# Performance work log

Measured on AMD Instinct MI355X. Metric: run time of the kernel, lower is better.

The kernel has to match this reference:

```python
import math
import jax, jax.numpy as jnp
from jax import lax


D_MODEL = 1024
BATCH = 8
SEQ = 4096
DEPTH = 2

SSM_GROUP = 16
N_GROUPS = D_MODEL // SSM_GROUP
SSM_STATE = 64
DT_MIN = 1e-3
DT_MAX = 1e-1
N_HEADS = 8
QK_NOPE = 128
QK_ROPE = 64
V_HEAD = 128
Q_LORA = 384
KV_LORA = 256
ROPE_THETA = 10000.0
Q_BLOCK = 128
SM_SCALE = (QK_NOPE + QK_ROPE) ** -0.5
NEG_INF = -1e30
D_FF = 4 * D_MODEL
N_A_LAYERS = DEPTH // 2
N_B_LAYERS = DEPTH - N_A_LAYERS
DN_ALPHA = (2 * DEPTH) ** 0.25
DN_BETA = (8 * DEPTH) ** -0.25
LN_EPS = 1e-5
RMS_EPS = 1e-6


def layer_norm(x, g, b):
    xf = x.astype(jnp.float32)
    mu = jnp.mean(xf, axis=-1, keepdims=True)
    var = jnp.mean(jnp.square(xf - mu), axis=-1, keepdims=True)
    y = (xf - mu) * lax.rsqrt(var + LN_EPS) * g.astype(jnp.float32) + b.astype(jnp.float32)
    return y.astype(x.dtype)


def rms_norm(x, g):
    xf = x.astype(jnp.float32)
    y = xf * lax.rsqrt(jnp.mean(jnp.square(xf), axis=-1, keepdims=True) + RMS_EPS) * g.astype(jnp.float32)
    return y.astype(x.dtype)


def rope_tables(positions):
    half = QK_ROPE // 2
    inv_freq = ROPE_THETA ** (-jnp.arange(half, dtype=jnp.float32) / half)
    ang = positions.astype(jnp.float32)[..., None] * inv_freq
    return jnp.cos(ang), jnp.sin(ang)


def apply_rope(x, cos, sin):
    x1, x2 = jnp.split(x.astype(jnp.float32), 2, axis=-1)
    return jnp.concatenate([x1 * cos - x2 * sin, x1 * sin + x2 * cos], axis=-1).astype(x.dtype)


def _complex_linear_combine(left, right):
    ar_l, ai_l, hr_l, hi_l = left
    ar_r, ai_r, hr_r, hi_r = right
    return (ar_r * ar_l - ai_r * ai_l,
            ar_r * ai_l + ai_r * ar_l,
            ar_r * hr_l - ai_r * hi_l + hr_r,
            ar_r * hi_l + ai_r * hr_l + hi_r)


def s5_mixer(x, lam_re, lam_im, log_dt, b_re, b_im, c_re, c_im, d_skip, w_glu, w_out):
    f32 = jnp.float32
    bsz, seq, _ = x.shape
    u = x.astype(f32).reshape(bsz, seq, N_GROUPS, SSM_GROUP)
    lr = lam_re.astype(f32)
    li = lam_im.astype(f32)
    dt = jnp.exp(log_dt.astype(f32))[:, None]
    mag = jnp.exp(lr * dt)
    a_re = mag * jnp.cos(li * dt)
    a_im = mag * jnp.sin(li * dt)
    inv_den = 1.0 / (lr * lr + li * li)
    coef_re = ((a_re - 1.0) * lr + a_im * li) * inv_den
    coef_im = (a_im * lr - (a_re - 1.0) * li) * inv_den
    br = b_re.astype(f32)
    bi = b_im.astype(f32)
    bb_re = coef_re[..., None] * br - coef_im[..., None] * bi
    bb_im = coef_re[..., None] * bi + coef_im[..., None] * br
    bu_re = jnp.einsum('bsgc,gpc->bsgp', u, bb_re)
    bu_im = jnp.einsum('bsgc,gpc->bsgp', u, bb_im)
    shape_a = (1, seq, N_GROUPS, SSM_STATE)
    a_re_t = jnp.broadcast_to(a_re, shape_a)
    a_im_t = jnp.broadcast_to(a_im, shape_a)
    _, _, h_re, h_im = lax.associative_scan(
        _complex_linear_combine, (a_re_t, a_im_t, bu_re, bu_im), axis=1)
    y = (jnp.einsum('bsgp,gcp->bsgc', h_re, c_re.astype(f32))
         - jnp.einsum('bsgp,gcp->bsgc', h_im, c_im.astype(f32)))
    y = y + d_skip.astype(f32).reshape(N_GROUPS, SSM_GROUP) * u
    y = jax.nn.gelu(y.reshape(bsz, seq, D_MODEL)).astype(x.dtype)
    val, gate = jnp.split(y @ w_glu, 2, axis=-1)
    return (val * jax.nn.sigmoid(gate)) @ w_out


def mla_shared_kv(h, kv_w_a, kv_norm_g, kv_w_b, cos, sin):
    bsz, seq, _ = h.shape
    c_kv, k_rope = jnp.split(h @ kv_w_a, [KV_LORA], axis=-1)
    c_kv = rms_norm(c_kv, kv_norm_g)
    k_rope = apply_rope(k_rope, cos, sin)
    kv = (c_kv @ kv_w_b).reshape(bsz, seq, N_HEADS, QK_NOPE + V_HEAD)
    k_nope, v = jnp.split(kv, [QK_NOPE], axis=-1)
    return k_nope, k_rope, v


def mla_mixer(h, q_w_a, q_norm_g, q_w_b, w_o, k_nope, k_rope, v, cos, sin):
    bsz, seq, _ = h.shape
    c_q = rms_norm(h @ q_w_a, q_norm_g)
    q = (c_q @ q_w_b).reshape(bsz, seq, N_HEADS, QK_NOPE + QK_ROPE)
    q_nope, q_rope = jnp.split(q, [QK_NOPE], axis=-1)
    q_rope = apply_rope(q_rope, cos[:, :, None, :], sin[:, :, None, :])
    n_blocks = seq // Q_BLOCK

    def to_blocks(t):
        return t.reshape(bsz, n_blocks, Q_BLOCK, *t.shape[2:]).swapaxes(0, 1)

    key_pos = jnp.arange(seq)

    def attend_block(args):
        blk, qn, qr = args
        s = (jnp.einsum('bqhd,bkhd->bhqk', qn, k_nope, preferred_element_type=jnp.float32)
             + jnp.einsum('bqhr,bkr->bhqk', qr, k_rope, preferred_element_type=jnp.float32)) * SM_SCALE
        q_pos = blk * Q_BLOCK + jnp.arange(Q_BLOCK)
        s = jnp.where(key_pos[None, :] <= q_pos[:, None], s, NEG_INF)
        p = jax.nn.softmax(s, axis=-1).astype(v.dtype)
        return jnp.einsum('bhqk,bkhd->bqhd', p, v)

    o = lax.map(attend_block, (jnp.arange(n_blocks), to_blocks(q_nope), to_blocks(q_rope)))
    o = o.swapaxes(0, 1).reshape(bsz, seq, N_HEADS * V_HEAD)
    return o @ w_o


def sq_relu_mlp(h, w1, w2):
    return jnp.square(jax.nn.relu(h @ w1)) @ w2


def setup_inputs(seed: int = 0) -> dict:
    key = jax.random.key(seed)
    k = jax.random.split(key, 24)
    f32 = jnp.float32

    def nrm(i, shape, scale):
        return jax.random.normal(k[i], shape, f32) * scale

    n_idx = jnp.arange(SSM_STATE, dtype=f32)
    return {
        'x': nrm(0, (BATCH, SEQ, D_MODEL), 1.0),
        'positions': jnp.broadcast_to(jnp.arange(SEQ, dtype=jnp.int32), (BATCH, SEQ)),
        'ln_mix_g': 1.0 + nrm(1, (DEPTH, D_MODEL), 0.02),
        'ln_mix_b': nrm(2, (DEPTH, D_MODEL), 0.02),
        'ln_ffn_g': 1.0 + nrm(3, (DEPTH, D_MODEL), 0.02),
        'ln_ffn_b': nrm(4, (DEPTH, D_MODEL), 0.02),
        'w_ff1': nrm(5, (DEPTH, D_MODEL, D_FF), D_MODEL ** -0.5),
        'w_ff2': nrm(6, (DEPTH, D_FF, D_MODEL), D_FF ** -0.5 * DN_BETA),
        'ssm_lam_re': -0.5 + nrm(7, (N_A_LAYERS, N_GROUPS, SSM_STATE), 0.01),
        'ssm_lam_im': math.pi * n_idx + nrm(8, (N_A_LAYERS, N_GROUPS, SSM_STATE), 0.01),
        'ssm_log_dt': jax.random.uniform(k[9], (N_A_LAYERS, N_GROUPS), f32, math.log(DT_MIN), math.log(DT_MAX)),
        'ssm_b_re': nrm(10, (N_A_LAYERS, N_GROUPS, SSM_STATE, SSM_GROUP), (2 * SSM_GROUP) ** -0.5),
        'ssm_b_im': nrm(11, (N_A_LAYERS, N_GROUPS, SSM_STATE, SSM_GROUP), (2 * SSM_GROUP) ** -0.5),
        'ssm_c_re': nrm(12, (N_A_LAYERS, N_GROUPS, SSM_GROUP, SSM_STATE), SSM_STATE ** -0.5),
        'ssm_c_im': nrm(13, (N_A_LAYERS, N_GROUPS, SSM_GROUP, SSM_STATE), SSM_STATE ** -0.5),
        'ssm_d': nrm(14, (N_A_LAYERS, D_MODEL), 1.0),
        'ssm_w_glu': nrm(15, (N_A_LAYERS, D_MODEL, 2 * D_MODEL), D_MODEL ** -0.5),
        'ssm_w_out': nrm(16, (N_A_LAYERS, D_MODEL, D_MODEL), D_MODEL ** -0.5 * DN_BETA),
        'kv_w_a': nrm(17, (D_MODEL, KV_LORA + QK_ROPE), D_MODEL ** -0.5),
        'kv_norm_g': 1.0 + nrm(18, (KV_LORA,), 0.02),
        'kv_w_b': nrm(19, (KV_LORA, N_HEADS * (QK_NOPE + V_HEAD)), KV_LORA ** -0.5),
        'q_w_a': nrm(20, (N_B_LAYERS, D_MODEL, Q_LORA), D_MODEL ** -0.5),
        'q_norm_g': 1.0 + nrm(21, (N_B_LAYERS, Q_LORA), 0.02),
        'q_w_b': nrm(22, (N_B_LAYERS, Q_LORA, N_HEADS * (QK_NOPE + QK_ROPE)), Q_LORA ** -0.5),
        'attn_w_o': nrm(23, (N_B_LAYERS, N_HEADS * V_HEAD, D_MODEL), (N_HEADS * V_HEAD) ** -0.5 * DN_BETA),
    }


def reference(x, positions, ln_mix_g, ln_mix_b, ln_ffn_g, ln_ffn_b, w_ff1, w_ff2,
              ssm_lam_re, ssm_lam_im, ssm_log_dt, ssm_b_re, ssm_b_im, ssm_c_re, ssm_c_im,
              ssm_d, ssm_w_glu, ssm_w_out, kv_w_a, kv_norm_g, kv_w_b,
              q_w_a, q_norm_g, q_w_b, attn_w_o):
    cos, sin = rope_tables(positions)
    h = x
    k_nope = k_rope = v = None
    for layer in range(DEPTH):
        if layer < N_A_LAYERS:
            i = layer
            mix = s5_mixer(h, ssm_lam_re[i], ssm_lam_im[i], ssm_log_dt[i], ssm_b_re[i], ssm_b_im[i],
                           ssm_c_re[i], ssm_c_im[i], ssm_d[i], ssm_w_glu[i], ssm_w_out[i])
        else:
            if layer == N_A_LAYERS:
                k_nope, k_rope, v = mla_shared_kv(h, kv_w_a, kv_norm_g, kv_w_b, cos, sin)
            j = layer - N_A_LAYERS
            mix = mla_mixer(h, q_w_a[j], q_norm_g[j], q_w_b[j], attn_w_o[j], k_nope, k_rope, v, cos, sin)
        h = layer_norm(DN_ALPHA * h + mix, ln_mix_g[layer], ln_mix_b[layer])
        h = layer_norm(DN_ALPHA * h + sq_relu_mlp(h, w_ff1[layer], w_ff2[layer]), ln_ffn_g[layer], ln_ffn_b[layer])
    return h
```

## Files before the change

kernel.hip:

```cpp
#include <hip/hip_runtime.h>
#include <hip/hip_bf16.h>
#include <hip/hip_cooperative_groups.h>
#include <cstdio>
#include <cstdint>
namespace cg = cooperative_groups;

namespace pg8 {
#define PG8_LAS __attribute__((address_space(3)))
typedef unsigned short bf16_t;
typedef short bf16x8 __attribute__((ext_vector_type(8)));
typedef float f32x4 __attribute__((ext_vector_type(4)));
typedef float f32x2 __attribute__((ext_vector_type(2)));
typedef unsigned u32x4 __attribute__((ext_vector_type(4)));
constexpr int BM = 256, BK = 64, HALF = 128, HTB = HALF * BK * 2, STAGE_BYTES = 8 * HTB, NXCD = 8, WGM = 8;

__host__ __device__ __forceinline__ int lds_byte(int r, int c) { const int st = (r >> 4) * 2 + (c >> 5), rr = r & 15, cc = c & 31, ob = rr * 64 + cc * 2; return st * 1024 + (ob ^ (((ob >> 9) & 1) << 5)); }
__host__ __device__ __forceinline__ void stage_rc(int b, int& R, int& C) { const int st = b / 1024, sb = b % 1024, swz = sb ^ (((sb >> 9) & 1) << 5); R = (st >> 1) * 16 + swz / 64; C = (st & 1) * 32 + (swz % 64) / 2; }
__host__ __device__ __forceinline__ int perm32(int rho) { const int n = rho >> 4, i = rho & 15; return 8 * (i >> 2) + 4 * n + (i & 3); }

struct Unit { int pm, pn; };
struct Gemm { const bf16_t* A; const bf16_t* Bt; int K, lda, ldb; unsigned tstepA, tstepB; };

struct StaticOrder {
    int nM, nN, nwg, G, c;
    __device__ void init(int M, int N, int G_, int c_) { nM = M / BM; nN = N / BM; nwg = nM * nN; G = G_; c = c_; }
    __device__ bool next(int i, Unit& u) const {
        const long L = (long)i * G + c; if (L >= nwg) return false;
        int wgid = (int)L; { const int q = nwg / NXCD, r = nwg % NXCD, xcd = wgid % NXCD, off = wgid / NXCD; wgid = (xcd < r ? xcd * (q + 1) : r * (q + 1) + (xcd - r) * q) + off; }
        const int nig = WGM * nN, gid = wgid / nig, fm = gid * WGM, gsz = (nM - fm) < WGM ? (nM - fm) : WGM;
        u.pm = fm + ((wgid % nig) % gsz); u.pn = (wgid % nig) / gsz; return true;
    }
};
struct BatchOrder {
    int nwg, G, c, mper, nper;
    __device__ void init(int ngroups, int mper_, int nper_, int G_, int c_) { mper = mper_; nper = nper_; nwg = ngroups * mper_ * nper_; G = G_; c = c_; }
    __device__ bool next(int i, Unit& u) const {
        const int L = i * G + c; if (L >= nwg) return false;
        const int per = mper * nper, g = L / per, r = L % per;
        u.pm = g * mper + r / nper; u.pn = g * nper + r % nper; return true;
    }
};

__device__ __forceinline__ unsigned cvt_pk_bf16(float lo, float hi) { unsigned r; asm volatile("v_cvt_pk_bf16_f32 %0, %1, %2" : "=v"(r) : "v"(lo), "v"(hi)); return r; }

typedef f32x4 Acc[2][2][4][2];

template <class Epi, class Sched, bool ALIGN_EPI>
__device__ __forceinline__ void gemm_phase(PG8_LAS unsigned char* lds, const Gemm g, const Sched& S, const Epi& E) {
    int tid_ = threadIdx.x; asm volatile("" : "+v"(tid_));
    const int tid = tid_, wid = __builtin_amdgcn_readfirstlane(tid >> 6), lane = tid & 63, wr = wid >> 2, wc = wid & 3, fr = lane & 15, fq = lane >> 4;
    const int K = g.K, nt = K / BK;
    unsigned voffA[2], voffB[2];
#pragma unroll
    for (int i = 0; i < 2; ++i) { int R, C; stage_rc(tid * 16 + i * 8192, R, C); const int Rb = Epi::PERM ? ((R & ~31) + perm32(R & 31)) : R;
        voffA[i] = (unsigned)(R * g.lda + C) * 2u; voffB[i] = (unsigned)(Rb * g.ldb + C) * 2u; }
    const size_t kstep = (size_t)(BK * 2);
    const size_t hstepA = (size_t)HALF * g.lda * 2, hstepB = (size_t)HALF * g.ldb * 2;
    const unsigned ldsw = (unsigned)wid * 1024u;
    const int aoff = lds_byte(wr * 64 + fr, fq * 8), boff = lds_byte(wc * 32 + fr, fq * 8);
#define PG8_SA(b, h) (((b) * 2 + (h)) * HTB)
#define PG8_SB(b, h) ((4 + (b) * 2 + (h)) * HTB)
#define PG8_STAGE(bufoff, gbase, voff) do { _Pragma("unroll") for (int _i = 0; _i < 2; ++_i) \
        __builtin_amdgcn_global_load_lds((const unsigned*)((const char*)(gbase) + (voff)[_i]), (PG8_LAS unsigned*)(lds + (bufoff) + ldsw + _i * 8192), 16, 0, 0); } while (0)
#define PG8_LDA(dst, b, h) do { _Pragma("unroll") for (int m = 0; m < 4; ++m) _Pragma("unroll") for (int k = 0; k < 2; ++k) dst[m][k] = *(const PG8_LAS bf16x8*)(lds + PG8_SA(b, h) + aoff + m * 2048 + k * 1024); } while (0)
#define PG8_LDB(dst, b, h) do { _Pragma("unroll") for (int n = 0; n < 2; ++n) _Pragma("unroll") for (int k = 0; k < 2; ++k) dst[n][k] = *(const PG8_LAS bf16x8*)(lds + PG8_SB(b, h) + boff + n * 2048 + k * 1024); } while (0)
#define PG8_MMA(ai, bj, At, Bt) do { __builtin_amdgcn_s_setprio(1); _Pragma("unroll") for (int m = 0; m < 4; ++m) _Pragma("unroll") for (int n = 0; n < 2; ++n) _Pragma("unroll") for (int k = 0; k < 2; ++k) \
        acc[ai][bj][m][n] = __builtin_amdgcn_mfma_f32_16x16x32_bf16(Bt[n][k], At[m][k], acc[ai][bj][m][n], 0, 0, 0); __builtin_amdgcn_s_setprio(0); } while (0)
#define PG8_WAIT_V(n) asm volatile("s_waitcnt vmcnt(" #n ")" ::: "memory")
#define PG8_WAIT_L(n) asm volatile("s_waitcnt lgkmcnt(" #n ")" ::: "memory")
#define PG8_BAR __builtin_amdgcn_s_barrier()
#define PG8_SCHED __builtin_amdgcn_sched_barrier(0)
    Unit cur, nxt; int ui = 0;
    if (!S.next(0, cur)) return;
    Acc acc;
#pragma unroll
    for (int a = 0; a < 2; ++a)
#pragma unroll
        for (int b = 0; b < 2; ++b)
#pragma unroll
            for (int m = 0; m < 4; ++m)
#pragma unroll
                for (int n = 0; n < 2; ++n) acc[a][b][m][n] = (f32x4){0.f, 0.f, 0.f, 0.f};
    bf16x8 At[4][2], B0[2][2], B1[2][2];
    const char* cA = (const char*)g.A + (size_t)cur.pm * g.tstepA; const char* cB = (const char*)g.Bt + (size_t)cur.pn * g.tstepB;
    PG8_STAGE(PG8_SB(0, 0), cB, voffB); PG8_STAGE(PG8_SB(0, 1), cB + hstepB, voffB); PG8_STAGE(PG8_SA(0, 0), cA, voffA); PG8_STAGE(PG8_SA(0, 1), cA + hstepA, voffA);
    if (wr == 1) PG8_BAR;
    PG8_WAIT_V(2); PG8_BAR;
    PG8_STAGE(PG8_SB(1, 0), cB + kstep, voffB); PG8_STAGE(PG8_SA(1, 0), cA + kstep, voffA); PG8_STAGE(PG8_SB(1, 1), cB + hstepB + kstep, voffB);
    PG8_WAIT_V(6); PG8_BAR;
    for (;;) {
        const bool has_next = S.next(ui + 1, nxt);
        const char* nA = has_next ? (const char*)g.A + (size_t)nxt.pm * g.tstepA : cA; const char* nB = has_next ? (const char*)g.Bt + (size_t)nxt.pn * g.tstepB : cB;
#pragma nounroll
        for (int t = 0; t < nt; t += 2) {
            const bool last = (t == nt - 2);
            const char* a1 = cA + (size_t)(t + 1) * kstep;
            const char* a2 = last ? nA : cA + (size_t)(t + 2) * kstep; const char* b2 = last ? nB : cB + (size_t)(t + 2) * kstep;
            const char* a3 = a2 + kstep; const char* b3 = b2 + kstep;
            PG8_LDB(B0, 0, 0); PG8_LDB(B1, 0, 1); PG8_SCHED; PG8_LDA(At, 0, 0); PG8_STAGE(PG8_SA(1, 1), a1 + hstepA, voffA);
            PG8_WAIT_V(8); PG8_WAIT_L(0); PG8_BAR; PG8_MMA(0, 0, At, B0); PG8_MMA(0, 1, At, B1); PG8_BAR; PG8_SCHED;
            PG8_LDA(At, 0, 1); PG8_STAGE(PG8_SB(0, 0), b2, voffB); PG8_STAGE(PG8_SB(0, 1), b2 + hstepB, voffB); PG8_STAGE(PG8_SA(0, 0), a2, voffA);
            PG8_WAIT_V(8); PG8_WAIT_L(0); PG8_BAR; PG8_MMA(1, 0, At, B0); PG8_MMA(1, 1, At, B1); PG8_BAR; PG8_SCHED;
            PG8_LDB(B0, 1, 0); PG8_LDB(B1, 1, 1); PG8_SCHED; PG8_LDA(At, 1, 0); PG8_STAGE(PG8_SA(0, 1), a2 + hstepA, voffA);
            PG8_WAIT_V(8); PG8_WAIT_L(0); PG8_BAR; PG8_MMA(0, 0, At, B0); PG8_MMA(0, 1, At, B1); PG8_BAR; PG8_SCHED;
            PG8_LDA(At, 1, 1); PG8_STAGE(PG8_SB(1, 0), b3, voffB); PG8_STAGE(PG8_SB(1, 1), b3 + hstepB, voffB); PG8_STAGE(PG8_SA(1, 0), a3, voffA);
            PG8_WAIT_V(8); PG8_WAIT_L(0); PG8_BAR; PG8_MMA(1, 0, At, B0); PG8_MMA(1, 1, At, B1); PG8_BAR; PG8_SCHED;
        }
        if constexpr (ALIGN_EPI) { if (wr == 0) PG8_BAR; }
        E(acc, cur, wr, wc, fr, fq);
        if (!has_next) break;
#pragma unroll
        for (int a = 0; a < 2; ++a)
#pragma unroll
            for (int b = 0; b < 2; ++b)
#pragma unroll
                for (int m = 0; m < 4; ++m)
#pragma unroll
                    for (int n = 0; n < 2; ++n) acc[a][b][m][n] = (f32x4){0.f, 0.f, 0.f, 0.f};
        cur = nxt; cA = nA; cB = nB; ++ui;
        if constexpr (ALIGN_EPI) { if (wr == 1) PG8_BAR; }
    }
    PG8_WAIT_V(0);
    if constexpr (!ALIGN_EPI) { if (wr == 0) PG8_BAR; }
    PG8_BAR;
#undef PG8_SA
#undef PG8_SB
#undef PG8_STAGE
#undef PG8_LDA
#undef PG8_LDB
#undef PG8_MMA
#undef PG8_WAIT_V
#undef PG8_WAIT_L
#undef PG8_BAR
#undef PG8_SCHED
}

__device__ __forceinline__ u32x4 pack8(f32x4 a, f32x4 b) { u32x4 w; w.x = cvt_pk_bf16(a[0], a[1]); w.y = cvt_pk_bf16(a[2], a[3]); w.z = cvt_pk_bf16(b[0], b[1]); w.w = cvt_pk_bf16(b[2], b[3]); return w; }

template <int ACT  > struct EpiBf16 {
    static constexpr bool PERM = true;
    bf16_t* O; int ldc; int gs;
    __device__ __forceinline__ void operator()(const Acc& acc, const Unit& u, int wr, int wc, int fr, int fq) const {
        const int row0 = u.pm * BM + wr * 64 + fr, col0 = u.pn * 2 * gs + wc * 32 + 8 * fq;
#pragma unroll
        for (int ai = 0; ai < 2; ++ai)
#pragma unroll
            for (int m = 0; m < 4; ++m) { bf16_t* rowp = O + (size_t)(row0 + ai * HALF + m * 16) * ldc + col0;
#pragma unroll
                for (int bj = 0; bj < 2; ++bj) { f32x4 v0 = acc[ai][bj][m][0], v1 = acc[ai][bj][m][1];
                    if (ACT == 1) { v0 = __builtin_elementwise_max(v0, (f32x4){0.f, 0.f, 0.f, 0.f}); v1 = __builtin_elementwise_max(v1, (f32x4){0.f, 0.f, 0.f, 0.f}); v0 = v0 * v0; v1 = v1 * v1; }
                    *(u32x4*)(rowp + bj * gs) = pack8(v0, v1); } }
    }
};
struct EpiGlu {
    static constexpr bool PERM = true;
    bf16_t* O; int ldc;
    __device__ __forceinline__ void operator()(const Acc& acc, const Unit& u, int wr, int wc, int fr, int fq) const {
        const int row0 = u.pm * BM + wr * 64 + fr, col0 = u.pn * HALF + wc * 32 + 8 * fq;
#pragma unroll
        for (int ai = 0; ai < 2; ++ai)
#pragma unroll
            for (int m = 0; m < 4; ++m) { bf16_t* rowp = O + (size_t)(row0 + ai * HALF + m * 16) * ldc + col0;
                f32x4 o[2];
#pragma unroll
                for (int n = 0; n < 2; ++n) { const f32x4 v = acc[ai][0][m][n], gt = acc[ai][1][m][n];
#pragma unroll
                    for (int j = 0; j < 4; ++j) o[n][j] = v[j] * __builtin_amdgcn_rcpf(1.0f + __expf(-gt[j])); }
                *(u32x4*)rowp = pack8(o[0], o[1]); }
    }
};
struct EpiRes {
    static constexpr bool PERM = false;
    const float* base; float* R; int ldc; float alpha;
    __device__ __forceinline__ void operator()(const Acc& acc, const Unit& u, int wr, int wc, int fr, int fq) const {
        const int row0 = u.pm * BM + wr * 64 + fr, col0 = u.pn * BM + wc * 32 + 4 * fq;
#pragma unroll
        for (int ai = 0; ai < 2; ++ai)
#pragma unroll
            for (int m = 0; m < 4; ++m) { const size_t off = (size_t)(row0 + ai * HALF + m * 16) * ldc + col0;
                f32x4 bs[2][2];
#pragma unroll
                for (int bj = 0; bj < 2; ++bj)
#pragma unroll
                    for (int n = 0; n < 2; ++n) bs[bj][n] = *(const f32x4*)(base + off + bj * HALF + n * 16);
#pragma unroll
                for (int bj = 0; bj < 2; ++bj)
#pragma unroll
                    for (int n = 0; n < 2; ++n) *(f32x4*)(R + off + bj * HALF + n * 16) = bs[bj][n] * alpha + acc[ai][bj][m][n];
                asm volatile("" ::: "memory"); }
    }
};
struct EpiF32 {
    static constexpr bool PERM = false;
    float* O; int ldc;
    __device__ __forceinline__ void operator()(const Acc& acc, const Unit& u, int wr, int wc, int fr, int fq) const {
        const int row0 = u.pm * BM + wr * 64 + fr, col0 = u.pn * BM + wc * 32 + 4 * fq;
#pragma unroll
        for (int ai = 0; ai < 2; ++ai)
#pragma unroll
            for (int m = 0; m < 4; ++m) { const size_t off = (size_t)(row0 + ai * HALF + m * 16) * ldc + col0;
#pragma unroll
                for (int bj = 0; bj < 2; ++bj)
#pragma unroll
                    for (int n = 0; n < 2; ++n) *(f32x4*)(O + off + bj * HALF + n * 16) = acc[ai][bj][m][n]; }
    }
};
struct EpiS1 {
    static constexpr bool PERM = false;
    float* E;
    __device__ __forceinline__ void operator()(const Acc& acc, const Unit& u, int wr, int wc, int fr, int fq) const {
        const int row0 = u.pm * BM + wr * 64 + fr, col0 = wc * 32 + 4 * fq;
#pragma unroll
        for (int ai = 0; ai < 2; ++ai)
#pragma unroll
            for (int m = 0; m < 4; ++m) { const size_t off = (size_t)(row0 + ai * HALF + m * 16) * 128 + col0;
#pragma unroll
                for (int n = 0; n < 2; ++n) *(f32x4*)(E + off + n * 16) = acc[ai][0][m][n]; }
    }
};
struct EpiS3 {
    static constexpr bool PERM = true;
    bf16_t* Y;
    __device__ __forceinline__ void operator()(const Acc& acc, const Unit& u, int wr, int wc, int fr, int fq) const {
        const int g = u.pm >> 2, rloc = (u.pm & 3) * BM + wr * 64 + fr;
        const int co0 = 8 * (fq & 1);
#pragma unroll
        for (int ai = 0; ai < 2; ++ai)
#pragma unroll
            for (int m = 0; m < 4; ++m) { const int r = rloc + ai * HALF + m * 16;
#pragma unroll
                for (int bj = 0; bj < 2; ++bj) { const int t = 16 * (u.pn & 1) + 8 * bj + 2 * wc + (fq >> 1);
                    f32x4 o[2];
#pragma unroll
                    for (int n = 0; n < 2; ++n)
#pragma unroll
                        for (int j = 0; j < 4; ++j) { const float v = acc[ai][bj][m][n][j]; const float z = 1.5957691216f * (v + 0.044715f * v * v * v);
                            o[n][j] = v * __builtin_amdgcn_rcpf(1.0f + __expf(-z)); }
                    *(u32x4*)(Y + ((size_t)r * 32 + t) * 1024 + g * 16 + co0) = pack8(o[0], o[1]); } }
    }
};
struct EpiQ {
    static constexpr bool PERM = true;
    bf16_t* Q; const float* CS;
    __device__ __forceinline__ void operator()(const Acc& acc, const Unit& u, int wr, int wc, int fr, int fq) const {
        const int row0 = u.pm * BM + wr * 64 + fr;
        const int h = u.pn * 4 + wc, i0 = 8 * fq;
#pragma unroll
        for (int ai = 0; ai < 2; ++ai)
#pragma unroll
            for (int m = 0; m < 4; ++m) { const int row = row0 + ai * HALF + m * 16;
                f32x4 o1[2], o2[2];
#pragma unroll
                for (int n = 0; n < 2; ++n) { const f32x4 cs = *(const f32x4*)(CS + (size_t)row * 64 + i0 + 4 * n), sn = *(const f32x4*)(CS + (size_t)row * 64 + 32 + i0 + 4 * n);
                    const f32x4 x1 = acc[ai][0][m][n], x2 = acc[ai][1][m][n];
                    o1[n] = x1 * cs - x2 * sn; o2[n] = x1 * sn + x2 * cs; }
                bf16_t* qp = Q + (size_t)row * 1536 + h * 192 + 128 + i0;
                *(u32x4*)qp = pack8(o1[0], o1[1]); *(u32x4*)(qp + 32) = pack8(o2[0], o2[1]);
                asm volatile("" ::: "memory"); }
    }
};
}

namespace att {
using bf16 = __hip_bfloat16;
typedef short bf16x8 __attribute__((ext_vector_type(8)));
typedef short s16x4 __attribute__((ext_vector_type(4)));
typedef float f32x16 __attribute__((ext_vector_type(16)));
typedef float f32x4 __attribute__((ext_vector_type(4)));
typedef unsigned u32x4 __attribute__((ext_vector_type(4)));
constexpr int NW = 8, QBLK = 32, KVBLK = 64, QB = NW * QBLK, DV = 128, DK = 192;
constexpr int SEQ = 4096, NQB = SEQ / QB;
constexpr int QS = 1536, KVS = 2048, KRS = 64, OS = 1024;
constexpr int SHM_V = KVBLK * DV * 2, SHM_K = KVBLK * DK * 2;
constexpr int NQR = 4, NQLDS = 12 - NQR, QSLOT = NQLDS * 1024;
constexpr int WS_OFF = 2 * SHM_V + 2 * SHM_K, QR_OFF = WS_OFF + NW * 64 * 4, LDS_BYTES = QR_OFF + NW * QSLOT;
constexpr float SCALE = 0.07216878364870322f;
constexpr float THR = 8.f;
#define KSWZ(row, colB) ((row) * 384 + ((colB) ^ (((row) & 7) << 4)))
#define SBAR() __builtin_amdgcn_sched_barrier(0)
__device__ __forceinline__ int v_st(int k, int c) { const int kk = (k & ~0xC) | ((k & 4) << 1) | ((k & 8) >> 1); return ((kk >> 3) * 4 + (c >> 5)) * 512 + ((kk & 7) * 32 + (c & 31)) * 2; }
__device__ __forceinline__ int v_rd_base(int lane) { return ((lane & 3) << 3) | (((lane >> 2) & 3) << 6) | (((lane >> 4) & 1) << 5) | (((lane >> 5) & 1) << 8); }
constexpr int v_rd_off(int d0, int ks, int half) { return d0 * 512 + ks * 4096 + half * 2048; }
__device__ __forceinline__ int crow(int r, int hi) { return (r & 3) + 8 * (r >> 2) + 4 * hi; }
__device__ __forceinline__ unsigned cvtpk(float lo, float hi) { unsigned r; asm volatile("v_cvt_pk_bf16_f32 %0, %1, %2" : "=v"(r) : "v"(lo), "v"(hi)); return r; }
__device__ __forceinline__ bf16x8 load8(const bf16* p) { return *reinterpret_cast<const bf16x8*>(p); }
__device__ __forceinline__ void mask_tile(f32x16& p0, f32x16& p1, int dq, unsigned W) {
    const float NEG = -__builtin_inff();
#pragma unroll
    for (int r = 0; r < 16; ++r) {
        const int c = (r & 3) + 8 * (r >> 2);
        if ((unsigned)(dq - c) >= W) p0[r] = NEG;
        if ((unsigned)(dq - c - 32) >= W) p1[r] = NEG;
    }
}
__device__ __forceinline__ void partialSM(f32x16& p0, f32x16& p1, float& m_reg, float& mn, float& alpha) {
    float pmax = p0[0]; for (int r = 1; r < 16; ++r) pmax = fmaxf(pmax, p0[r]); for (int r = 0; r < 16; ++r) pmax = fmaxf(pmax, p1[r]);
    { auto rr = __builtin_amdgcn_permlane32_swap(__float_as_uint(pmax), __float_as_uint(pmax), false, false);
      pmax = fmaxf(__uint_as_float(rr[0]), __uint_as_float(rr[1])); }
    constexpr float C2 = 1.4426950408889634f * SCALE;
    if (__builtin_expect(__all((pmax - m_reg) * SCALE <= THR), 1)) { mn = m_reg; alpha = 1.f; }
    else { mn = fmaxf(m_reg, pmax); alpha = __builtin_amdgcn_exp2f((m_reg - mn) * C2); m_reg = mn; }
    const float mnL = -mn * C2;
    for (int r = 0; r < 16; ++r) p0[r] = fmaf(p0[r], C2, mnL); for (int r = 0; r < 16; ++r) p1[r] = fmaf(p1[r], C2, mnL);
    for (int r = 0; r < 16; ++r) p0[r] = __builtin_amdgcn_exp2f(p0[r]);
}
__device__ __forceinline__ void finishSM(f32x16& p0, f32x16& p1, float alpha, float& l_reg, bf16x8& pa0, bf16x8& pa1, bf16x8& pa2, bf16x8& pa3) {
    for (int r = 0; r < 16; ++r) p1[r] = __builtin_amdgcn_exp2f(p1[r]);
    float ps = 0; for (int r = 0; r < 16; ++r) ps += p0[r]; for (int r = 0; r < 16; ++r) ps += p1[r];
    { auto rr = __builtin_amdgcn_permlane32_swap(__float_as_uint(ps), __float_as_uint(ps), false, false);
      ps = __uint_as_float(rr[0]) + __uint_as_float(rr[1]); }
    l_reg = l_reg * alpha + ps;
#define PK4(P, B_, OUT) do { unsigned a0 = cvtpk(P[B_+0], P[B_+1]), a1 = cvtpk(P[B_+2], P[B_+3]);                          \
        unsigned b0 = cvtpk(P[B_+4], P[B_+5]), b1 = cvtpk(P[B_+6], P[B_+7]);                                             \
        auto r0 = __builtin_amdgcn_permlane32_swap(a0, b0, false, false); auto r1 = __builtin_amdgcn_permlane32_swap(a1, b1, false, false); \
        u32x4 w = {r0[0], r1[0], r0[1], r1[1]}; OUT = *reinterpret_cast<bf16x8*>(&w); } while (0)
    PK4(p0, 0, pa0); PK4(p0, 8, pa1); PK4(p1, 0, pa2); PK4(p1, 8, pa3);
#undef PK4
}
template <int KB>
__device__ __forceinline__ void qkt(f32x16& p0, f32x16& p1, const char* K_lds, int r32, int hi, const bf16x8* qr, const char* qrope) {
    p0 = f32x16{}; p1 = f32x16{};
    const char* kb[4];
#pragma unroll
    for (int dd = 0; dd < 4; ++dd) kb[dd] = K_lds + KB * SHM_K + KSWZ(r32, (dd * 16 + hi * 8) * 2);
#pragma unroll
    for (int d0 = 0; d0 < NQR; ++d0) { const char* a = kb[d0 & 3] + (d0 >> 2) * 128;
        bf16x8 b0 = *reinterpret_cast<const bf16x8*>(a);
        bf16x8 b1 = *reinterpret_cast<const bf16x8*>(a + 32 * 384);
        p0 = __builtin_amdgcn_mfma_f32_32x32x16_bf16(b0, qr[d0], p0, 0, 0, 0);
        p1 = __builtin_amdgcn_mfma_f32_32x32x16_bf16(b1, qr[d0], p1, 0, 0, 0); }
#pragma unroll
    for (int d0 = NQR; d0 < 12; ++d0) { const char* a = kb[d0 & 3] + (d0 >> 2) * 128;
        bf16x8 b0 = *reinterpret_cast<const bf16x8*>(a);
        bf16x8 b1 = *reinterpret_cast<const bf16x8*>(a + 32 * 384);
        bf16x8 q = *reinterpret_cast<const bf16x8*>(qrope + (d0 - NQR) * 1024);
        p0 = __builtin_amdgcn_mfma_f32_32x32x16_bf16(b0, q, p0, 0, 0, 0);
        p1 = __builtin_amdgcn_mfma_f32_32x32x16_bf16(b1, q, p1, 0, 0, 0); }
}
template <int VB>
__device__ __forceinline__ void pv_tile(f32x16* o, int vb0, bf16x8 pa0, bf16x8 pa1, bf16x8 pa2, bf16x8 pa3) {
#define TRRD(dst, off) asm volatile("ds_read_b64_tr_b16 %0, %1 offset:%2" : "=&v"(dst) : "v"(vb0), "i"(off) : "memory")
#define PV_D0(d0) do { s16x4 l0, l1, l2, l3, h0, h1, h2, h3; constexpr int b_ = VB * SHM_V + v_rd_off(d0, 0, 0); \
        TRRD(l0, b_); TRRD(h0, b_ + 2048); TRRD(l1, b_ + 4096); TRRD(h1, b_ + 6144); TRRD(l2, b_ + 8192); TRRD(h2, b_ + 10240); TRRD(l3, b_ + 12288); TRRD(h3, b_ + 14336); \
        asm volatile("s_waitcnt lgkmcnt(0)" ::: "memory"); SBAR();   \
        o[d0] = __builtin_amdgcn_mfma_f32_32x32x16_bf16(pa0, (bf16x8){l0[0], l0[1], l0[2], l0[3], h0[0], h0[1], h0[2], h0[3]}, o[d0], 0, 0, 0);   \
        o[d0] = __builtin_amdgcn_mfma_f32_32x32x16_bf16(pa1, (bf16x8){l1[0], l1[1], l1[2], l1[3], h1[0], h1[1], h1[2], h1[3]}, o[d0], 0, 0, 0);   \
        o[d0] = __builtin_amdgcn_mfma_f32_32x32x16_bf16(pa2, (bf16x8){l2[0], l2[1], l2[2], l2[3], h2[0], h2[1], h2[2], h2[3]}, o[d0], 0, 0, 0);   \
        o[d0] = __builtin_amdgcn_mfma_f32_32x32x16_bf16(pa3, (bf16x8){l3[0], l3[1], l3[2], l3[3], h3[0], h3[1], h3[2], h3[3]}, o[d0], 0, 0, 0); } while (0)
    PV_D0(0); PV_D0(1); PV_D0(2); PV_D0(3);
#undef PV_D0
#undef TRRD
}
struct BlockRef { const bf16* Q; const bf16* K; const bf16* V; const bf16* KR; bf16* O; int P0; };
struct Seam { bf16x8 qr[NQR]; bf16x8 st_v0, st_v1, st_k0, st_k1, st_k2; };
#define ROWK(p, k0, rr) (((p) + (size_t)(k0) * KVS) + (unsigned)((rr) * KVS + sc))
#define VMW() asm volatile("s_waitcnt vmcnt(0)" ::: "memory")
#define VMWN(n) asm volatile("s_waitcnt vmcnt(%0)" :: "i"(n) : "memory")
#define SLOAD_H(Kp, Vp, KRp, k0) do { S.st_v0 = load8(ROWK(Vp, k0, sr)); S.st_v1 = load8(ROWK(Vp, k0, 32 + sr));              \
                         S.st_k0 = load8(ROWK(Kp, k0, sr)); S.st_k1 = load8(ROWK(Kp, k0, 32 + sr)); S.st_k2 = load8(((KRp) + (size_t)(k0) * KRS) + (unsigned)(rr8 * KRS + rc8)); } while (0)
#define SWRITE_HK(bf) do { *(bf16x8*)(K_lds + (bf) * SHM_K + kws) = S.st_k0; *(bf16x8*)(K_lds + (bf) * SHM_K + kws + 32 * 384) = S.st_k1; *(bf16x8*)(K_lds + (bf) * SHM_K + kws2) = S.st_k2; } while (0)
#define SWRITE_HV(bf) do { *(bf16x8*)(V_lds + (bf) * SHM_V + vst0) = S.st_v0; *(bf16x8*)(V_lds + (bf) * SHM_V + vst1) = S.st_v1; } while (0)
#define SWRITE_H(bf) do { SWRITE_HV(bf); SWRITE_HK(bf); } while (0)
__device__ __forceinline__ void attn_prime(const BlockRef& cur, char* lds, Seam& S) {
    int tid_ = threadIdx.x; asm volatile("" : "+v"(tid_));
    const int tid = tid_, wid = __builtin_amdgcn_readfirstlane(tid >> 6), lane = tid & 63, r32 = lane & 31, hi = lane >> 5;
    const int sr = tid >> 4, sc = (tid & 15) * 8, kws = KSWZ(sr, sc * 2), rr8 = tid >> 3, rc8 = (tid & 7) * 8, kws2 = KSWZ(rr8, (128 + rc8) * 2); char* K_lds = lds + 2 * SHM_V;
    char* qrope = lds + QR_OFF + wid * QSLOT + lane * 16;
    const bf16* qrow = cur.Q + (size_t)(wid * QBLK + r32) * QS + hi * 8;
#pragma unroll
    for (int d0 = 0; d0 < NQR; ++d0) S.qr[d0] = load8(qrow + d0 * 16);
#pragma unroll
    for (int d0 = NQR; d0 < 12; ++d0) *(bf16x8*)(qrope + (d0 - NQR) * 1024) = load8(qrow + d0 * 16);
    SLOAD_H(cur.K, cur.V, cur.KR, 0); VMW(); SWRITE_HK(0);
    __syncthreads();
}
__device__ __forceinline__ void attn_block(const BlockRef& cur, const BlockRef& nxt, char* lds, Seam& S) {
    int tid_ = threadIdx.x; asm volatile("" : "+v"(tid_));
    const int tid = tid_, wid = __builtin_amdgcn_readfirstlane(tid >> 6), lane = tid & 63, r32 = lane & 31, hi = lane >> 5;
    constexpr int W = SEQ;
    const int NT = (cur.P0 + QB - 1) / KVBLK + 1;
    const int qlo = cur.P0 + wid * QBLK, qm = qlo + r32 - 4 * hi;
    char* V_lds = lds; char* K_lds = lds + 2 * SHM_V;
    float* ws = (float*)(lds + WS_OFF) + wid * 64; float* li_l = ws, * al_l = ws + 32;
    char* qrope = lds + QR_OFF + wid * QSLOT + lane * 16;
    float m_reg = -1e30f, l_reg = 0; f32x16 o[4] = {};
    const int sr = tid >> 4, sc = (tid & 15) * 8, vst0 = v_st(sr, sc), vst1 = v_st(32 + sr, sc), kws = KSWZ(sr, sc * 2);
    const int rr8 = tid >> 3, rc8 = (tid & 7) * 8, kws2 = KSWZ(rr8, (128 + rc8) * 2);
    const int vb0 = (int)(uintptr_t)V_lds + v_rd_base(lane);
    const bf16* Kh = cur.K; const bf16* Vh = cur.V; const bf16* KRh = cur.KR;
#define RESC(a) do { if (__any((a) < 1.f)) { if (hi == 0) al_l[r32] = (a); asm volatile("s_waitcnt lgkmcnt(0)" ::: "memory");              \
                     for (int d_ = 0; d_ < 4; ++d_) for (int r = 0; r < 16; ++r) o[d_][r] *= al_l[crow(r, hi)]; } } while (0)
#define KBASE(t) ((t) * KVBLK)
#define MASKT(P0_, P1_, t) do { const int kb_ = KBASE(t); if (kb_ + KVBLK - 1 > qlo) mask_tile(P0_, P1_, qm - kb_, (unsigned)W); } while (0)
    constexpr int NQL = NQR;
#define SEAM_K0() do { VMWN(NQL); SWRITE_HK(0); SBAR(); } while (0)
    f32x16 pA0, pA1, pB0, pB1; float mnA, mnB, alA, alB; bf16x8 pa0, pa1, pa2, pa3;
    SWRITE_HV(0); SBAR();
    if (NT > 1) { SLOAD_H(Kh, Vh, KRh, KBASE(1)); }
    SBAR(); qkt<0>(pA0, pA1, K_lds, r32, hi, S.qr, qrope);
    MASKT(pA0, pA1, 0); partialSM(pA0, pA1, m_reg, mnA, alA);
    if (NT > 1) { VMW(); SWRITE_H(1); }
    __syncthreads();
#define HALF_STEP(PX0, PX1, mnX, alX, PY0, PY1, alY, t, KB, VB, SB) do {                                                      \
        SBAR(); qkt<KB>(PX0, PX1, K_lds, r32, hi, S.qr, qrope);                                                               \
        finishSM(PY0, PY1, alY, l_reg, pa0, pa1, pa2, pa3); SBAR();                                                           \
        if ((t) + 1 < NT) { SLOAD_H(Kh, Vh, KRh, KBASE((t) + 1)); SBAR(); }                                                   \
        pv_tile<VB>(o, vb0, pa0, pa1, pa2, pa3); MASKT(PX0, PX1, (t)); partialSM(PX0, PX1, m_reg, mnX, alX);                  \
        __syncthreads();                                                                                                      \
        if ((t) + 1 < NT) { VMW(); SWRITE_H(SB); }                                                                            \
        RESC(alX); __syncthreads(); } while (0)
    for (int t = 1; t + 1 < NT; t += 2) {
        HALF_STEP(pB0, pB1, mnB, alB, pA0, pA1, alA, t, 1, 0, 0);
        HALF_STEP(pA0, pA1, mnA, alA, pB0, pB1, alB, t + 1, 0, 1, 1);
    }
    const bool even = (NT & 1) == 0;
    if (even) { SBAR(); qkt<1>(pB0, pB1, K_lds, r32, hi, S.qr, qrope); SBAR(); }
    SLOAD_H(nxt.K, nxt.V, nxt.KR, 0); SBAR();
    const bf16* nqrow = nxt.Q + (size_t)(wid * QBLK + r32) * QS + hi * 8;
#pragma unroll
    for (int d0 = 0; d0 < NQR; ++d0) S.qr[d0] = load8(nqrow + d0 * 16);
    SBAR();
    finishSM(pA0, pA1, alA, l_reg, pa0, pa1, pa2, pa3); SBAR();
    pv_tile<0>(o, vb0, pa0, pa1, pa2, pa3);
    if (even) { MASKT(pB0, pB1, NT - 1); partialSM(pB0, pB1, m_reg, mnB, alB); __syncthreads(); RESC(alB);
        finishSM(pB0, pB1, alB, l_reg, pa0, pa1, pa2, pa3); SBAR(); pv_tile<1>(o, vb0, pa0, pa1, pa2, pa3); }
    SBAR(); SEAM_K0();
    if (hi == 0) li_l[r32] = l_reg; asm volatile("s_waitcnt lgkmcnt(0)" ::: "memory");
    float rli[16];
#pragma unroll
    for (int r = 0; r < 16; ++r) rli[r] = __builtin_amdgcn_rcpf(li_l[crow(r, hi)]);
    bf16* Ow = cur.O + (size_t)(wid * QBLK) * OS;
#pragma unroll
    for (int r = 0; r < 16; ++r) { const int orow = crow(r, hi);
#pragma unroll
        for (int d0 = 0; d0 < 4; ++d0) { const float v = o[d0][r] * rli[r];
            const float vn = __shfl_xor(v, 1);
            if ((r32 & 1) == 0) *(unsigned*)(Ow + (size_t)orow * OS + d0 * 32 + r32) = cvtpk(v, vn); } }
#pragma unroll
    for (int d0 = NQR; d0 < 12; ++d0) *(bf16x8*)(qrope + (d0 - NQR) * 1024) = load8(nqrow + d0 * 16);
    __syncthreads();
#undef RESC
#undef KBASE
#undef MASKT
#undef SEAM_K0
#undef HALF_STEP
}
#undef ROWK
#undef VMW
#undef VMWN
#undef SLOAD_H
#undef SWRITE_HK
#undef SWRITE_HV
#undef SWRITE_H
struct Tensors { const bf16* Q; const bf16* KV; const bf16* KR; bf16* O; };
__device__ __forceinline__ BlockRef mk_ref(const Tensors& T, int bh, int qb) {
    const int b = bh >> 3, h = bh & 7; BlockRef r;
    r.Q = T.Q + ((size_t)b * SEQ + (size_t)qb * QB) * QS + h * DK;
    r.K = T.KV + (size_t)b * SEQ * KVS + h * 256; r.V = r.K + 128;
    r.KR = T.KR + (size_t)b * SEQ * KRS;
    r.O = T.O + ((size_t)b * SEQ + (size_t)qb * QB) * OS + h * DV; r.P0 = qb * QB;
    return r;
}
__device__ __forceinline__ void attn_phase(char* lds, const Tensors& T, int G, int vcu) {
    constexpr int NX = NQB / 2, TOTAL = 64 * NX;
    int L = vcu; if (L >= TOTAL) return;
    int bh = L / NX, x = L % NX, pass = 0;
    BlockRef cur = mk_ref(T, bh, x);
    Seam S;
    attn_prime(cur, lds, S);
    for (;;) {
        const bool more_pass = pass == 0, more_item = L + G < TOTAL, last = !more_pass && !more_item;
        int bhn = bh, xn = x, passn = pass + 1, Ln = L;
        if (!more_pass) { passn = 0; Ln = more_item ? L + G : L; bhn = Ln / NX; xn = Ln % NX; }
        const BlockRef nxt = last ? cur : mk_ref(T, bhn, passn ? NQB - 1 - xn : xn);
        attn_block(cur, nxt, lds, S);
        if (last) break;
        cur = nxt; bh = bhn; x = xn; pass = passn; L = Ln;
    }
}
}

constexpr int NWAVES = 8;
constexpr int BATCH = 8, SEQ = 4096, D = 1024, FF = 4096, M = BATCH * SEQ;
constexpr int NG = 64, NP = 64, CH = 32, NCH = SEQ / CH, XG_LD = 640, RPG = BATCH * NCH;
constexpr float LN_EPS = 1e-5f, RMS_EPS = 1e-6f, DN_ALPHA = 1.4142135623730951f;
constexpr size_t MiB = 1u << 20;
constexpr size_t WS_WGLU = 1 * MiB, WS_WOUT = 5 * MiB, WS_W1 = 7 * MiB, WS_W2 = 23 * MiB, WS_WQKVA = 39 * MiB, WS_WKVB = 41 * MiB, WS_WQB = 42 * MiB, WS_WO = 44 * MiB;
constexpr size_t WS_W1G = 46 * MiB, WS_TG = 55 * MiB, WS_KBUF = 95 * MiB, WS_AL = 97 * MiB, WS_XG = 98 * MiB, WS_E = 178 * MiB, WS_YACT = 210 * MiB, WS_G = 274 * MiB;
constexpr size_t WS_HB = 400 * MiB, WS_HID = 98 * MiB;
constexpr size_t WS_CQKV = 98 * MiB, WS_CKV = 194 * MiB, WS_CQ = 210 * MiB, WS_KR = 234 * MiB, WS_CS = 238 * MiB, WS_KV = 246 * MiB, WS_Q = 374 * MiB, WS_O = 98 * MiB;
constexpr size_t WS_END = 470 * MiB;
constexpr int LDS_BYTES = 153600;

#define GAS __attribute__((address_space(1)))
#define LAS __attribute__((address_space(3)))
typedef unsigned short bf16;
typedef unsigned v4u __attribute__((ext_vector_type(4)));
typedef unsigned v2u __attribute__((ext_vector_type(2)));
typedef float f32x4 __attribute__((ext_vector_type(4)));
typedef float f32x2 __attribute__((ext_vector_type(2)));
#define LDS_WAIT() asm volatile("s_waitcnt lgkmcnt(0)" ::: "memory")
__device__ __forceinline__ unsigned f2bf(float f) { unsigned u = __builtin_bit_cast(unsigned, f); return (u + 0x7fffu + ((u >> 16) & 1u)) >> 16; }
__device__ __forceinline__ unsigned pk2(float lo, float hi) { return f2bf(lo) | (f2bf(hi) << 16); }
__device__ __forceinline__ float wave_sum(float v) {
#pragma unroll
    for (int o = 1; o < 64; o <<= 1) v += __shfl_xor(v, o);
    return v;
}
__device__ __forceinline__ void sincos_red(float ang, float& s, float& c) {
    const float n = rintf(ang * 0.15915494309189535f);
    float r = fmaf(-n, 6.2831854820251465f, ang); r = fmaf(-n, -1.7484556e-7f, r);
    s = sinf(r); c = cosf(r);
}
__device__ __forceinline__ void cpow_a(float lrdt, float lidt, float k, float& re, float& im) {
    const float mag = expf(k * lrdt); float s, c; sincos_red(k * lidt, s, c); re = mag * c; im = mag * s;
}

struct Args { const void* in[25]; float* out; unsigned char* ws; };
__device__ __forceinline__ int launder(int v) { asm volatile("" : "+v"(v)); return v; }

__device__ __forceinline__ int map_row(int mode, int n0) {
    if (mode == 0) return n0;
    if (mode == 1) { const int gate = n0 >= 1024, c = gate ? n0 - 1024 : n0; return 256 * (c >> 7) + (gate ? 128 : 0) + (c & 127); }
    const int h = n0 / 192, d = n0 % 192;
    if (d < 128) return h * 128 + d;
    const int half = d >= 160, i = d - 128 - 32 * half;
    return 1024 + (h >> 2) * 256 + half * 128 + (h & 3) * 32 + i;
}
__device__ __forceinline__ void transpose_item(const float* W, int K, int N, bf16* WT, int row_off, int mode, LAS float* scr, int item, int lane) {
    const int nblk = N / 32, kb = item / nblk, nb = item % nblk, k0 = 64 * kb, n0 = 32 * nb;
#pragma unroll 8
    for (int i = 0; i < 32; ++i) { const int kk = 2 * i + (lane >> 5); scr[kk * 33 + (lane & 31)] = W[(size_t)(k0 + kk) * N + n0 + (lane & 31)]; }
    LDS_WAIT(); asm volatile("" ::: "memory");
    const int c = lane & 7, r0 = row_off + map_row(mode, n0);
#pragma unroll
    for (int j = 0; j < 4; ++j) { const int n = (lane >> 3) + 8 * j; const LAS float* s = scr + (8 * c) * 33 + n;
        v4u o; o.x = pk2(s[0 * 33], s[1 * 33]); o.y = pk2(s[2 * 33], s[3 * 33]); o.z = pk2(s[4 * 33], s[5 * 33]); o.w = pk2(s[6 * 33], s[7 * 33]);
        *(v4u*)(WT + (size_t)(r0 + n) * K + k0 + 8 * c) = o; }
    LDS_WAIT(); asm volatile("" ::: "memory");
}
__device__ __forceinline__ void ln_row(float* row, bf16* orow, const float* g, const float* b, int lane) {
    f32x4* xr = (f32x4*)row + lane;
    f32x4 v[4]; float s = 0.f;
#pragma unroll
    for (int j = 0; j < 4; ++j) { v[j] = xr[64 * j]; s += (v[j].x + v[j].y) + (v[j].z + v[j].w); }
    const float mean = wave_sum(s) * (1.f / D); float s2 = 0.f;
#pragma unroll
    for (int j = 0; j < 4; ++j) { v[j] = v[j] - mean; s2 += (v[j].x * v[j].x + v[j].y * v[j].y) + (v[j].z * v[j].z + v[j].w * v[j].w); }
    const float rstd = 1.f / sqrtf(wave_sum(s2) * (1.f / D) + LN_EPS);
#pragma unroll
    for (int j = 0; j < 4; ++j) { const f32x4 gg = *((const f32x4*)g + lane + 64 * j), bb = *((const f32x4*)b + lane + 64 * j);
        const f32x4 y = v[j] * rstd * gg + bb; xr[64 * j] = y;
        if (orow) { v2u w; w.x = pk2(y.x, y.y); w.y = pk2(y.z, y.w); *((v2u*)orow + lane + 64 * j) = w; } }
}

__global__ void __launch_bounds__(NWAVES * 64, 2) mega_fwd(Args args) {
    extern __shared__ __attribute__((aligned(16))) unsigned char lds[];
    cg::grid_group grid = cg::this_grid();
    LAS unsigned char* ldsl = (LAS unsigned char*)lds;
    const int tid = threadIdx.x, lane0 = tid & 63, wave = __builtin_amdgcn_readfirstlane(tid >> 6);
    const int G = gridDim.x, bx = blockIdx.x;
    const int vcu = (G % 8 == 0) ? (bx % 8) * (G / 8) + bx / 8 : bx;
    const int gw = vcu * NWAVES + wave, NGW = G * NWAVES;
    unsigned char* ws = args.ws;
    const float* x = (const float*)args.in[0]; const int* positions = (const int*)args.in[1];
    const float* ln_mix_g = (const float*)args.in[2]; const float* ln_mix_b = (const float*)args.in[3];
    const float* ln_ffn_g = (const float*)args.in[4]; const float* ln_ffn_b = (const float*)args.in[5];
    const float* w_ff1 = (const float*)args.in[6]; const float* w_ff2 = (const float*)args.in[7];
    const float* lam_re = (const float*)args.in[8]; const float* lam_im = (const float*)args.in[9]; const float* log_dt = (const float*)args.in[10];
    const float* b_re = (const float*)args.in[11]; const float* b_im = (const float*)args.in[12]; const float* c_re = (const float*)args.in[13]; const float* c_im = (const float*)args.in[14];
    const float* ssm_d = (const float*)args.in[15]; const float* w_glu = (const float*)args.in[16]; const float* w_out = (const float*)args.in[17];
    const float* kv_w_a = (const float*)args.in[18]; const float* kv_norm_g = (const float*)args.in[19]; const float* kv_w_b = (const float*)args.in[20];
    const float* q_w_a = (const float*)args.in[21]; const float* q_norm_g = (const float*)args.in[22]; const float* q_w_b = (const float*)args.in[23]; const float* attn_w_o = (const float*)args.in[24];
    float* R = args.out;
    bf16* Wglu_t = (bf16*)(ws + WS_WGLU); bf16* Wout_t = (bf16*)(ws + WS_WOUT); bf16* W1_t = (bf16*)(ws + WS_W1); bf16* W2_t = (bf16*)(ws + WS_W2);
    bf16* Wqkva_t = (bf16*)(ws + WS_WQKVA); bf16* Wkvb_t = (bf16*)(ws + WS_WKVB); bf16* Wqb_t = (bf16*)(ws + WS_WQB); bf16* Wo_t = (bf16*)(ws + WS_WO);
    bf16* W1g = (bf16*)(ws + WS_W1G); bf16* Tg = (bf16*)(ws + WS_TG); float* Kbuf = (float*)(ws + WS_KBUF); float* AL = (float*)(ws + WS_AL);
    bf16* Xg = (bf16*)(ws + WS_XG); float* Ebuf = (float*)(ws + WS_E); bf16* Yact = (bf16*)(ws + WS_YACT); bf16* Gb = (bf16*)(ws + WS_G);
    bf16* Hb = (bf16*)(ws + WS_HB); bf16* HID = (bf16*)(ws + WS_HID);
    float* CQKV = (float*)(ws + WS_CQKV); bf16* CKV = (bf16*)(ws + WS_CKV); bf16* CQ = (bf16*)(ws + WS_CQ); bf16* KR = (bf16*)(ws + WS_KR); float* CS = (float*)(ws + WS_CS);
    bf16* KV = (bf16*)(ws + WS_KV); bf16* Qb = (bf16*)(ws + WS_Q); bf16* Ob = (bf16*)(ws + WS_O);

    {
        const int lane = launder(lane0);
        LAS float* scr = (LAS float*)(ldsl + wave * 16384);
        constexpr int I_GLU = 16 * 64, I_OUT = 16 * 32, I_F1 = 16 * 128, I_F2 = 64 * 32, I_KVA = 16 * 10, I_QA = 16 * 12, I_KVB = 4 * 64, I_QB = 6 * 48, I_WO = 16 * 32;
        constexpr int NT_ITEMS = I_GLU + I_OUT + 2 * I_F1 + 2 * I_F2 + I_KVA + I_QA + I_KVB + I_QB + I_WO;
        for (int it = gw; it < NT_ITEMS; it += NGW) {
            int r = it;
            if (r < I_GLU) { transpose_item(w_glu, 1024, 2048, Wglu_t, 0, 1, scr, r, lane); continue; } r -= I_GLU;
            if (r < I_OUT) { transpose_item(w_out, 1024, 1024, Wout_t, 0, 0, scr, r, lane); continue; } r -= I_OUT;
            if (r < I_F1) { transpose_item(w_ff1, 1024, 4096, W1_t, 0, 0, scr, r, lane); continue; } r -= I_F1;
            if (r < I_F1) { transpose_item(w_ff1 + (size_t)1024 * 4096, 1024, 4096, W1_t + (size_t)4096 * 1024, 0, 0, scr, r, lane); continue; } r -= I_F1;
            if (r < I_F2) { transpose_item(w_ff2, 4096, 1024, W2_t, 0, 0, scr, r, lane); continue; } r -= I_F2;
            if (r < I_F2) { transpose_item(w_ff2 + (size_t)4096 * 1024, 4096, 1024, W2_t + (size_t)1024 * 4096, 0, 0, scr, r, lane); continue; } r -= I_F2;
            if (r < I_KVA) { transpose_item(kv_w_a, 1024, 320, Wqkva_t, 0, 0, scr, r, lane); continue; } r -= I_KVA;
            if (r < I_QA) { transpose_item(q_w_a, 1024, 384, Wqkva_t, 320, 0, scr, r, lane); continue; } r -= I_QA;
            if (r < I_KVB) { transpose_item(kv_w_b, 256, 2048, Wkvb_t, 0, 0, scr, r, lane); continue; } r -= I_KVB;
            if (r < I_QB) { transpose_item(q_w_b, 384, 1536, Wqb_t, 0, 2, scr, r, lane); continue; } r -= I_QB;
            transpose_item(attn_w_o, 1024, 1024, Wo_t, 0, 0, scr, r, lane);
        }
        for (int i = gw * 64 + lane; i < 8192; i += NGW * 64) { *((v4u*)(Wqkva_t + (size_t)704 * 1024) + i) = (v4u){0u, 0u, 0u, 0u}; *((v4u*)(W1g + (size_t)NG * 128 * 512) + i) = (v4u){0u, 0u, 0u, 0u}; }
        for (int it = gw; it < 4096 + 2048 + 2048 + 64; it += NGW) {
            if (it < 4096) {
                const int g = it >> 6, p = it & 63;
                const float lr = lam_re[g * 64 + p], li = lam_im[g * 64 + p], dt = expf(log_dt[g]), lrdt = lr * dt, lidt = li * dt;
                float are, aim; cpow_a(lrdt, lidt, 1.f, are, aim);
                const float inv = 1.0f / (lr * lr + li * li), cre = ((are - 1.0f) * lr + aim * li) * inv, cim = (aim * lr - (are - 1.0f) * li) * inv;
                const int c = lane & 15;
                const float br = b_re[(size_t)(g * 64 + p) * 16 + c], bi = b_im[(size_t)(g * 64 + p) * 16 + c];
                const float bbre = cre * br - cim * bi, bbim = cre * bi + cim * br;
#pragma unroll
                for (int i = 0; i < 8; ++i) { const int s = (lane >> 4) + 4 * i; float pr, pi; cpow_a(lrdt, lidt, (float)(31 - s), pr, pi);
                    W1g[(size_t)(g * 128 + p) * 512 + s * 16 + c] = (bf16)f2bf(pr * bbre - pi * bbim);
                    W1g[(size_t)(g * 128 + 64 + p) * 512 + s * 16 + c] = (bf16)f2bf(pr * bbim + pi * bbre); }
            } else if (it < 4096 + 2048) {
                const int r = it - 4096, g = r >> 5, j = r & 31;
                LAS float* sbr = scr; LAS float* sbi = scr + 1024; LAS float* scre = scr + 2048; LAS float* scim = scr + 3072;
#pragma unroll
                for (int q = 0; q < 4; ++q) { const int idx = (q * 64 + lane) * 4;
                    *(LAS f32x4*)(sbr + idx) = *(const f32x4*)(b_re + (size_t)g * 1024 + idx); *(LAS f32x4*)(sbi + idx) = *(const f32x4*)(b_im + (size_t)g * 1024 + idx);
                    *(LAS f32x4*)(scre + idx) = *(const f32x4*)(c_re + (size_t)g * 1024 + idx); *(LAS f32x4*)(scim + idx) = *(const f32x4*)(c_im + (size_t)g * 1024 + idx); }
                const int p = lane;
                const float lr = lam_re[g * 64 + p], li = lam_im[g * 64 + p], dt = expf(log_dt[g]), lrdt = lr * dt, lidt = li * dt;
                float are, aim; cpow_a(lrdt, lidt, 1.f, are, aim);
                const float inv = 1.0f / (lr * lr + li * li), cre = ((are - 1.0f) * lr + aim * li) * inv, cim = (aim * lr - (are - 1.0f) * li) * inv;
                float pr, pi; cpow_a(lrdt, lidt, (float)j, pr, pi);
                const float zre = pr * cre - pi * cim, zim = pr * cim + pi * cre;
                LDS_WAIT(); asm volatile("" ::: "memory");
                const int ci = lane & 15, cog = lane >> 4;
                float acc4[4] = {0.f, 0.f, 0.f, 0.f};
                for (int pp = 0; pp < 64; ++pp) {
                    const float zr = __shfl(zre, pp), zi = __shfl(zim, pp), br = sbr[pp * 16 + ci], bi = sbi[pp * 16 + ci];
                    const float xr = zr * br - zi * bi, xi = zr * bi + zi * br;
#pragma unroll
                    for (int k = 0; k < 4; ++k) acc4[k] += scre[(cog + 4 * k) * 64 + pp] * xr - scim[(cog + 4 * k) * 64 + pp] * xi;
                }
#pragma unroll
                for (int k = 0; k < 4; ++k) { const int co = cog + 4 * k; float v = acc4[k]; if (j == 0 && co == ci) v += ssm_d[g * 16 + co];
                    Kbuf[((size_t)(g * 32 + j) * 16 + co) * 16 + ci] = v; }
                LDS_WAIT(); asm volatile("" ::: "memory");
            } else if (it < 4096 + 4096) {
                const int r = it - 6144, g = r >> 5, t = r & 31, p = lane;
                const float lr = lam_re[g * 64 + p], li = lam_im[g * 64 + p], dt = expf(log_dt[g]);
                float pr, pi; cpow_a(lr * dt, li * dt, (float)(t + 1), pr, pi);
#pragma unroll 4
                for (int co = 0; co < 16; ++co) { const float cr = c_re[(size_t)(g * 16 + co) * 64 + p], cim_ = c_im[(size_t)(g * 16 + co) * 64 + p];
                    bf16* rowp = Tg + (size_t)(g * 512 + t * 16 + co) * XG_LD + 512;
                    rowp[p] = (bf16)f2bf(cr * pr - cim_ * pi); rowp[64 + p] = (bf16)f2bf(-(cr * pi + cim_ * pr)); }
            } else {
                const int g = it - 8192, p = lane;
                const float lr = lam_re[g * 64 + p], li = lam_im[g * 64 + p], dt = expf(log_dt[g]);
                float pr, pi; cpow_a(lr * dt, li * dt, 32.f, pr, pi);
                AL[(g * 64 + p) * 2] = pr; AL[(g * 64 + p) * 2 + 1] = pi;
            }
        }
        for (int tok = gw; tok < M; tok += NGW) {
            const f32x4* src = (const f32x4*)(x + (size_t)tok * D + lane * 16);
            const f32x4 v0 = src[0], v1 = src[1], v2 = src[2], v3 = src[3];
            v4u o0, o1; o0.x = pk2(v0.x, v0.y); o0.y = pk2(v0.z, v0.w); o0.z = pk2(v1.x, v1.y); o0.w = pk2(v1.z, v1.w);
            o1.x = pk2(v2.x, v2.y); o1.y = pk2(v2.z, v2.w); o1.z = pk2(v3.x, v3.y); o1.w = pk2(v3.z, v3.w);
            v4u* dst = (v4u*)(Xg + ((size_t)lane * RPG + (tok >> 5)) * XG_LD + (tok & 31) * 16);
            dst[0] = o0; dst[1] = o1;
        }
    }
    grid.sync();
    {
        pg8::Gemm g{Xg, W1g, 512, XG_LD, 512, (unsigned)(256 * XG_LD * 2), (unsigned)(128 * 512 * 2)};
        pg8::BatchOrder S; S.init(NG, 4, 1, G, bx);
        pg8::EpiS1 E{Ebuf};
        pg8::gemm_phase<pg8::EpiS1, pg8::BatchOrder, true>(ldsl, g, S, E);
        const int lane = launder(lane0);
        for (int it = gw; it < 2048; it += NGW) {
            const int g_ = it >> 5, t = it & 31, ci = lane & 15;
            for (int co = 0; co < 16; ++co) {
                bf16* rowp = Tg + (size_t)(g_ * 512 + t * 16 + co) * XG_LD;
#pragma unroll
                for (int i = 0; i < 8; ++i) { const int s = (lane >> 4) + 4 * i;
                    const float v = s <= t ? Kbuf[((size_t)(g_ * 32 + (t - s)) * 16 + co) * 16 + ci] : 0.f;
                    rowp[s * 16 + ci] = (bf16)f2bf(v); }
            }
        }
    }
    grid.sync();
    if (wave < 2) {
        const int item = bx * 2 + wave;
        if (item < NG * BATCH) {
            const int g_ = item >> 3, b = item & 7, p = launder(lane0);
            const float ar = AL[(g_ * 64 + p) * 2], ai = AL[(g_ * 64 + p) * 2 + 1];
            float hr = 0.f, hi = 0.f;
            const float* Ep = Ebuf + ((size_t)g_ * RPG + b * NCH) * 128 + p;
            bf16* Hp = Xg + ((size_t)g_ * RPG + b * NCH) * XG_LD + 512 + p;
            for (int c0 = 0; c0 < NCH; c0 += 8) {
                float er[8], ei[8];
#pragma unroll
                for (int k = 0; k < 8; ++k) { er[k] = Ep[(size_t)(c0 + k) * 128]; ei[k] = Ep[(size_t)(c0 + k) * 128 + 64]; }
#pragma unroll
                for (int k = 0; k < 8; ++k) { Hp[(size_t)(c0 + k) * XG_LD] = (bf16)f2bf(hr); Hp[(size_t)(c0 + k) * XG_LD + 64] = (bf16)f2bf(hi);
                    const float nr = ar * hr - ai * hi + er[k], ni = ar * hi + ai * hr + ei[k]; hr = nr; hi = ni; }
            }
        }
    }
    grid.sync();
    {
        pg8::Gemm g{Xg, Tg, XG_LD, XG_LD, XG_LD, (unsigned)(256 * XG_LD * 2), (unsigned)(256 * XG_LD * 2)};
        pg8::BatchOrder S; S.init(NG, 4, 2, G, bx);
        pg8::EpiS3 E{Yact};
        pg8::gemm_phase<pg8::EpiS3, pg8::BatchOrder, true>(ldsl, g, S, E);
    }
    grid.sync();
    {
        pg8::Gemm g{Yact, Wglu_t, 1024, 1024, 1024, (unsigned)(256 * 1024 * 2), (unsigned)(256 * 1024 * 2)};
        pg8::StaticOrder S; S.init(M, 2048, G, bx);
        pg8::EpiGlu E{Gb, 1024};
        pg8::gemm_phase<pg8::EpiGlu, pg8::StaticOrder, true>(ldsl, g, S, E);
    }
    grid.sync();
    {
        pg8::Gemm g{Gb, Wout_t, 1024, 1024, 1024, (unsigned)(256 * 1024 * 2), (unsigned)(256 * 1024 * 2)};
        pg8::StaticOrder S; S.init(M, 1024, G, bx);
        pg8::EpiRes E{x, R, 1024, DN_ALPHA};
        pg8::gemm_phase<pg8::EpiRes, pg8::StaticOrder, true>(ldsl, g, S, E);
    }
    grid.sync();
#pragma unroll
    for (int layer = 0; layer < 2; ++layer) {
        if (layer == 1) {
            {
                pg8::Gemm g{Hb, Wqkva_t, 1024, 1024, 1024, (unsigned)(256 * 1024 * 2), (unsigned)(256 * 1024 * 2)};
                pg8::StaticOrder S; S.init(M, 768, G, bx);
                pg8::EpiF32 E{CQKV, 768};
                pg8::gemm_phase<pg8::EpiF32, pg8::StaticOrder, true>(ldsl, g, S, E);
            }
            grid.sync();
            const int lane = launder(lane0);
            for (int tok = gw; tok < M; tok += NGW) {
                const float* row = CQKV + (size_t)tok * 768;
                const f32x4 kv = *((const f32x4*)row + lane);
                const f32x2 q0 = *((const f32x2*)(row + 320) + lane * 3), q1 = *((const f32x2*)(row + 320) + lane * 3 + 1), q2 = *((const f32x2*)(row + 320) + lane * 3 + 2);
                const float skv = wave_sum(kv.x * kv.x + kv.y * kv.y + kv.z * kv.z + kv.w * kv.w);
                const float sq = wave_sum(q0.x * q0.x + q0.y * q0.y + q1.x * q1.x + q1.y * q1.y + q2.x * q2.x + q2.y * q2.y);
                const float rkv = 1.0f / sqrtf(skv * (1.0f / 256.0f) + RMS_EPS), rq = 1.0f / sqrtf(sq * (1.0f / 384.0f) + RMS_EPS);
                const f32x4 gk = *((const f32x4*)kv_norm_g + lane);
                v2u wkv; wkv.x = pk2(kv.x * rkv * gk.x, kv.y * rkv * gk.y); wkv.y = pk2(kv.z * rkv * gk.z, kv.w * rkv * gk.w);
                *((v2u*)(CKV + (size_t)tok * 256) + lane) = wkv;
                const float* gq = q_norm_g + lane * 6;
                unsigned* qo = (unsigned*)(CQ + (size_t)tok * 384) + lane * 3;
                qo[0] = pk2(q0.x * rq * gq[0], q0.y * rq * gq[1]); qo[1] = pk2(q1.x * rq * gq[2], q1.y * rq * gq[3]); qo[2] = pk2(q2.x * rq * gq[4], q2.y * rq * gq[5]);
                if (lane < 32) {
                    const float pos = (float)positions[tok];
                    const float invf = exp2f(-(float)lane * (13.287712379549449f / 32.0f));
                    float sn, cs; sincos_red(pos * invf, sn, cs);
                    CS[(size_t)tok * 64 + lane] = cs; CS[(size_t)tok * 64 + 32 + lane] = sn;
                    const float x1 = row[256 + lane], x2 = row[288 + lane];
                    KR[(size_t)tok * 64 + lane] = (bf16)f2bf(x1 * cs - x2 * sn); KR[(size_t)tok * 64 + 32 + lane] = (bf16)f2bf(x1 * sn + x2 * cs);
                }
            }
            grid.sync();
            {
                pg8::Gemm g{CKV, Wkvb_t, 256, 256, 256, (unsigned)(256 * 256 * 2), (unsigned)(256 * 256 * 2)};
                pg8::StaticOrder S; S.init(M, 2048, G, bx);
                pg8::EpiBf16<0> E{KV, 2048, 128};
                pg8::gemm_phase<pg8::EpiBf16<0>, pg8::StaticOrder, true>(ldsl, g, S, E);
            }
            {
                pg8::Gemm g{CQ, Wqb_t, 384, 384, 384, (unsigned)(256 * 384 * 2), (unsigned)(256 * 384 * 2)};
                pg8::StaticOrder S; S.init(M, 1024, G, bx);
                pg8::EpiBf16<0> E{Qb, 1536, 192};
                pg8::gemm_phase<pg8::EpiBf16<0>, pg8::StaticOrder, true>(ldsl, g, S, E);
            }
            {
                pg8::Gemm g{CQ, Wqb_t + (size_t)1024 * 384, 384, 384, 384, (unsigned)(256 * 384 * 2), (unsigned)(256 * 384 * 2)};
                pg8::StaticOrder S; S.init(M, 512, G, bx);
                pg8::EpiQ E{Qb, CS};
                pg8::gemm_phase<pg8::EpiQ, pg8::StaticOrder, true>(ldsl, g, S, E);
            }
            grid.sync();
            {
                const att::Tensors T{(const att::bf16*)Qb, (const att::bf16*)KV, (const att::bf16*)KR, (att::bf16*)Ob};
                att::attn_phase((char*)lds, T, G, vcu);
            }
            grid.sync();
            {
                pg8::Gemm g{Ob, Wo_t, 1024, 1024, 1024, (unsigned)(256 * 1024 * 2), (unsigned)(256 * 1024 * 2)};
                pg8::StaticOrder S; S.init(M, 1024, G, bx);
                pg8::EpiRes E{R, R, 1024, DN_ALPHA};
                pg8::gemm_phase<pg8::EpiRes, pg8::StaticOrder, true>(ldsl, g, S, E);
            }
            grid.sync();
        }
        { const int lane = launder(lane0); for (int m = gw; m < M; m += NGW) ln_row(R + (size_t)m * D, Hb + (size_t)m * D, ln_mix_g + layer * D, ln_mix_b + layer * D, lane); }
        grid.sync();
        {
            pg8::Gemm g{Hb, W1_t + (size_t)layer * 4096 * 1024, 1024, 1024, 1024, (unsigned)(256 * 1024 * 2), (unsigned)(256 * 1024 * 2)};
            pg8::StaticOrder S; S.init(M, 4096, G, bx);
            pg8::EpiBf16<1> E{HID, 4096, 128};
            pg8::gemm_phase<pg8::EpiBf16<1>, pg8::StaticOrder, true>(ldsl, g, S, E);
        }
        grid.sync();
        {
            pg8::Gemm g{HID, W2_t + (size_t)layer * 1024 * 4096, 4096, 4096, 4096, (unsigned)(256 * 4096 * 2), (unsigned)(256 * 4096 * 2)};
            pg8::StaticOrder S; S.init(M, 1024, G, bx);
            pg8::EpiRes E{R, R, 1024, DN_ALPHA};
            pg8::gemm_phase<pg8::EpiRes, pg8::StaticOrder, true>(ldsl, g, S, E);
        }
        grid.sync();
        { const int lane = launder(lane0); for (int m = gw; m < M; m += NGW) ln_row(R + (size_t)m * D, layer == 0 ? Hb + (size_t)m * D : (bf16*)nullptr, ln_ffn_g + layer * D, ln_ffn_b + layer * D, lane); }
        if (layer == 0) grid.sync();
    }
}

extern "C" void kernel_launch(void* const* d_in, const int* in_sizes, int n_in, void* d_out, int out_size, void* d_ws, size_t ws_size, hipStream_t stream) {
    static int grid = 0;
    if (grid == 0) {
        if (n_in != 25 || in_sizes[0] != M * D || out_size != M * D || ws_size < WS_END) { fprintf(stderr, "kernel_launch: unexpected shapes (n_in %d, in0 %d, out %d, ws %zu)\n", n_in, n_in > 0 ? in_sizes[0] : -1, out_size, ws_size); grid = -1; return; }
        int dev = 0, cus = 0, per_cu = 0;
        if (hipGetDevice(&dev) != hipSuccess || hipDeviceGetAttribute(&cus, hipDeviceAttributeMultiprocessorCount, dev) != hipSuccess) { grid = -1; return; }
        if (hipFuncSetAttribute((const void*)mega_fwd, hipFuncAttributeMaxDynamicSharedMemorySize, LDS_BYTES) != hipSuccess) { fprintf(stderr, "kernel_launch: hipFuncSetAttribute failed\n"); grid = -1; return; }
        if (hipOccupancyMaxActiveBlocksPerMultiprocessor(&per_cu, (const void*)mega_fwd, NWAVES * 64, LDS_BYTES) != hipSuccess || per_cu < 1) per_cu = 1;
        (void)hipGetLastError();
        grid = cus;
    }
    if (grid < 0) return;
    Args a{};
    for (int i = 0; i < 25; ++i) a.in[i] = d_in[i];
    a.out = (float*)d_out; a.ws = (unsigned char*)d_ws;
    void* kargs[] = {&a};
    hipError_t e = hipLaunchCooperativeKernel((const void*)mega_fwd, dim3(grid), dim3(NWAVES * 64), kargs, LDS_BYTES, stream);
    if (e != hipSuccess) fprintf(stderr, "kernel_launch: cooperative launch failed: %s (grid %d)\n", hipGetErrorString(e), grid);
}
```

Baseline: 2.937 ms.

## Replace cooperative grid.sync with hierarchical per-XCD atomic barrier and spill kernel args to LDS

Swaps most grid.sync calls in the megakernel for a two-level barrier: blocks first arrive on a per-XCD counter, then one representative per XCD arrives on a top-level counter, with spin-wait timeouts. Kernel argument and workspace pointers are kept in LDS and read back with readfirstlane, and attention block references are now built inside the block rather than carried between iterations. Both aim to cut barrier latency and register pressure in the persistent kernel. The change also adds an extra barrier inside qkt and PROBE-gated repetition hooks that are off by default. The risks are correctness of the hand-written memory fences and hangs or timeouts if the counters misbehave.

```diff
diff --git a/kernel.hip b/kernel.hip
--- a/kernel.hip
+++ b/kernel.hip
@@ -4,6 +4,9 @@
 #include <cstdio>
 #include <cstdint>
 namespace cg = cooperative_groups;
+#ifndef PROBE
+#define PROBE 0
+#endif
 
 namespace pg8 {
 #define PG8_LAS __attribute__((address_space(3)))
@@ -335,7 +338,8 @@
         bf16x8 b1 = *reinterpret_cast<const bf16x8*>(a + 32 * 384);
         bf16x8 q = *reinterpret_cast<const bf16x8*>(qrope + (d0 - NQR) * 1024);
         p0 = __builtin_amdgcn_mfma_f32_32x32x16_bf16(b0, q, p0, 0, 0, 0);
-        p1 = __builtin_amdgcn_mfma_f32_32x32x16_bf16(b1, q, p1, 0, 0, 0); }
+        p1 = __builtin_amdgcn_mfma_f32_32x32x16_bf16(b1, q, p1, 0, 0, 0);
+        if (d0 == 7) SBAR(); }
 }
 template <int VB>
 __device__ __forceinline__ void pv_tile(f32x16* o, int vb0, bf16x8 pa0, bf16x8 pa1, bf16x8 pa2, bf16x8 pa3) {
@@ -352,6 +356,15 @@
 #undef TRRD
 }
 struct BlockRef { const bf16* Q; const bf16* K; const bf16* V; const bf16* KR; bf16* O; int P0; };
+struct Tensors { const bf16* Q; const bf16* KV; const bf16* KR; bf16* O; };
+__device__ __forceinline__ BlockRef mk_ref(const Tensors& T, int bh, int qb) {
+    const int b = bh >> 3, h = bh & 7; BlockRef r;
+    r.Q = T.Q + ((size_t)b * SEQ + (size_t)qb * QB) * QS + h * DK;
+    r.K = T.KV + (size_t)b * SEQ * KVS + h * 256; r.V = r.K + 128;
+    r.KR = T.KR + (size_t)b * SEQ * KRS;
+    r.O = T.O + ((size_t)b * SEQ + (size_t)qb * QB) * OS + h * DV; r.P0 = qb * QB;
+    return r;
+}
 struct Seam { bf16x8 qr[NQR]; bf16x8 st_v0, st_v1, st_k0, st_k1, st_k2; };
 #define ROWK(p, k0, rr) (((p) + (size_t)(k0) * KVS) + (unsigned)((rr) * KVS + sc))
 #define VMW() asm volatile("s_waitcnt vmcnt(0)" ::: "memory")
@@ -374,7 +387,8 @@
     SLOAD_H(cur.K, cur.V, cur.KR, 0); VMW(); SWRITE_HK(0);
     __syncthreads();
 }
-__device__ __forceinline__ void attn_block(const BlockRef& cur, const BlockRef& nxt, char* lds, Seam& S) {
+__device__ __forceinline__ void attn_block(const Tensors& T, int bh, int qb, int bhn, int qbn, char* lds, Seam& S) {
+    const BlockRef cur = mk_ref(T, bh, qb);
     int tid_ = threadIdx.x; asm volatile("" : "+v"(tid_));
     const int tid = tid_, wid = __builtin_amdgcn_readfirstlane(tid >> 6), lane = tid & 63, r32 = lane & 31, hi = lane >> 5;
     constexpr int W = SEQ;
@@ -415,8 +429,10 @@
     }
     const bool even = (NT & 1) == 0;
     if (even) { SBAR(); qkt<1>(pB0, pB1, K_lds, r32, hi, S.qr, qrope); SBAR(); }
-    SLOAD_H(nxt.K, nxt.V, nxt.KR, 0); SBAR();
-    const bf16* nqrow = nxt.Q + (size_t)(wid * QBLK + r32) * QS + hi * 8;
+    const bf16* nqrow;
+    { const BlockRef nxt = mk_ref(T, bhn, qbn);
+      SLOAD_H(nxt.K, nxt.V, nxt.KR, 0); SBAR();
+      nqrow = nxt.Q + (size_t)(wid * QBLK + r32) * QS + hi * 8; }
 #pragma unroll
     for (int d0 = 0; d0 < NQR; ++d0) S.qr[d0] = load8(nqrow + d0 * 16);
     SBAR();
@@ -429,7 +445,7 @@
     float rli[16];
 #pragma unroll
     for (int r = 0; r < 16; ++r) rli[r] = __builtin_amdgcn_rcpf(li_l[crow(r, hi)]);
-    bf16* Ow = cur.O + (size_t)(wid * QBLK) * OS;
+    bf16* Ow = mk_ref(T, bh, qb).O + (size_t)(wid * QBLK) * OS;
 #pragma unroll
     for (int r = 0; r < 16; ++r) { const int orow = crow(r, hi);
 #pragma unroll
@@ -452,30 +468,21 @@
 #undef SWRITE_HK
 #undef SWRITE_HV
 #undef SWRITE_H
-struct Tensors { const bf16* Q; const bf16* KV; const bf16* KR; bf16* O; };
-__device__ __forceinline__ BlockRef mk_ref(const Tensors& T, int bh, int qb) {
-    const int b = bh >> 3, h = bh & 7; BlockRef r;
-    r.Q = T.Q + ((size_t)b * SEQ + (size_t)qb * QB) * QS + h * DK;
-    r.K = T.KV + (size_t)b * SEQ * KVS + h * 256; r.V = r.K + 128;
-    r.KR = T.KR + (size_t)b * SEQ * KRS;
-    r.O = T.O + ((size_t)b * SEQ + (size_t)qb * QB) * OS + h * DV; r.P0 = qb * QB;
-    return r;
-}
 __device__ __forceinline__ void attn_phase(char* lds, const Tensors& T, int G, int vcu) {
     constexpr int NX = NQB / 2, TOTAL = 64 * NX;
     int L = vcu; if (L >= TOTAL) return;
     int bh = L / NX, x = L % NX, pass = 0;
-    BlockRef cur = mk_ref(T, bh, x);
     Seam S;
-    attn_prime(cur, lds, S);
+    { const BlockRef c0 = mk_ref(T, bh, x); attn_prime(c0, lds, S); }
+#pragma nounroll
     for (;;) {
         const bool more_pass = pass == 0, more_item = L + G < TOTAL, last = !more_pass && !more_item;
         int bhn = bh, xn = x, passn = pass + 1, Ln = L;
         if (!more_pass) { passn = 0; Ln = more_item ? L + G : L; bhn = Ln / NX; xn = Ln % NX; }
-        const BlockRef nxt = last ? cur : mk_ref(T, bhn, passn ? NQB - 1 - xn : xn);
-        attn_block(cur, nxt, lds, S);
+        const int qb = pass ? NQB - 1 - x : x, qbn = last ? qb : (passn ? NQB - 1 - xn : xn);
+        attn_block(T, bh, qb, last ? bh : bhn, qbn, lds, S);
         if (last) break;
-        cur = nxt; bh = bhn; x = xn; pass = passn; L = Ln;
+        bh = bhn; x = xn; pass = passn; L = Ln;
     }
 }
 }
@@ -490,7 +497,8 @@
 constexpr size_t WS_HB = 400 * MiB, WS_HID = 98 * MiB;
 constexpr size_t WS_CQKV = 98 * MiB, WS_CKV = 194 * MiB, WS_CQ = 210 * MiB, WS_KR = 234 * MiB, WS_CS = 238 * MiB, WS_KV = 246 * MiB, WS_Q = 374 * MiB, WS_O = 98 * MiB;
 constexpr size_t WS_END = 470 * MiB;
-constexpr int LDS_BYTES = 153600;
+constexpr int LDS_BYTES = 153600, MISC_OFF = 153600 - 512;
+static_assert(att::LDS_BYTES <= MISC_OFF && pg8::STAGE_BYTES <= MISC_OFF, "LDS map");
 
 #define GAS __attribute__((address_space(1)))
 #define LAS __attribute__((address_space(3)))
@@ -516,6 +524,73 @@
     const float mag = expf(k * lrdt); float s, c; sincos_red(k * lidt, s, c); re = mag * c; im = mag * s;
 }
 
+
+__device__ __forceinline__ const void* argp(volatile LAS unsigned* misc, int i) {
+    const unsigned lo = __builtin_amdgcn_readfirstlane(misc[16 + 2 * i]), hi = __builtin_amdgcn_readfirstlane(misc[16 + 2 * i + 1]);
+    return (const void*)(((unsigned long long)hi << 32) | lo);
+}
+#define XB_TMO      128
+#define XB_XCNT(j)  (256  + 64 * (j))
+#define XB_XSUB(j)  (1280 + 64 * (j))
+#define XB_XGEN(j)  (2304 + 64 * (j))
+#define XB_TOP      3328
+#define XB_TOPGEN   3392
+#define XCD_BAR_WORDS 3456
+#define XB_SPIN_CAP (1u << 22)
+__device__ __forceinline__ unsigned xb_ld(unsigned* p)              { return __hip_atomic_load(p, __ATOMIC_RELAXED, __HIP_MEMORY_SCOPE_AGENT); }
+__device__ __forceinline__ unsigned xb_add(unsigned* p, unsigned v) { return __hip_atomic_fetch_add(p, v, __ATOMIC_RELAXED, __HIP_MEMORY_SCOPE_AGENT); }
+__device__ __forceinline__ unsigned xb_xcc_id() { return (unsigned)__builtin_amdgcn_s_getreg((3 << 11) | 20) & 0xFu; }
+#define XB_SPIN(cond, bar) do { unsigned _sp = 0; while (cond) { __builtin_amdgcn_s_sleep(1); \
+    if ((++_sp & 255u) == 0u) { if (xb_ld(&(bar)[XB_TMO])) break; if (_sp > XB_SPIN_CAP) { atomicAdd(&(bar)[XB_TMO], 1u); break; } } } } while (0)
+struct XcdBarrier { unsigned* bar; unsigned x; volatile LAS unsigned* st; };
+__device__ __forceinline__ XcdBarrier xcd_barrier_post(unsigned* bar, volatile LAS unsigned* st) {
+    XcdBarrier b; b.bar = bar; b.x = xb_xcc_id(); b.st = st;
+    if (threadIdx.x == 0) (void)xb_add(&bar[XB_XCNT(b.x)], 1u);
+    return b;
+}
+__device__ __forceinline__ void xcd_barrier_complete(unsigned* bar, unsigned x, unsigned& nloc, unsigned& nx) {
+    const unsigned G = gridDim.x * gridDim.y * gridDim.z;
+    unsigned sum, cnt, mine, sp = 0u;
+    for (;;) {
+        sum = 0u; cnt = 0u; mine = 0u;
+#pragma unroll
+        for (unsigned j = 0; j < 16; ++j) { const unsigned c = xb_ld(&bar[XB_XCNT(j)]); sum += c; cnt += (c > 0u) ? 1u : 0u; mine = (j == x) ? c : mine; }
+        if (sum == G) break;
+        __builtin_amdgcn_s_sleep(1);
+        if ((++sp & 255u) == 0u) { if (xb_ld(&bar[XB_TMO])) break; if (sp > XB_SPIN_CAP) { atomicAdd(&bar[XB_TMO], 1u); break; } }
+    }
+    nloc = mine > 0u ? mine : 1u; nx = cnt > 0u ? cnt : 1u;
+}
+__device__ __forceinline__ void xcd_barrier(volatile LAS unsigned* misc) {
+    asm volatile("s_waitcnt vmcnt(0)" ::: "memory");
+    __syncthreads();
+    if (threadIdx.x == 0) {
+        XcdBarrier b; b.bar = (unsigned*)argp(misc, 26); b.x = misc[10]; b.st = misc + 8;
+        unsigned* bar = b.bar;
+        __builtin_amdgcn_s_waitcnt(0);
+        unsigned nloc = b.st[0], nx = b.st[1];
+        if (nloc == 0u) { xcd_barrier_complete(bar, b.x, nloc, nx); b.st[0] = nloc; b.st[1] = nx; }
+        const unsigned old = xb_add(&bar[XB_XSUB(b.x)], 1u);
+        const unsigned gen = old / nloc;
+        if (old + 1u == (gen + 1u) * nloc) {
+            __builtin_amdgcn_fence(__ATOMIC_RELEASE, "agent");
+            asm volatile("s_waitcnt vmcnt(0)" ::: "memory");
+            const unsigned og = xb_add(&bar[XB_TOP], 1u);
+            const unsigned tg = og / nx;
+            if (og + 1u == (tg + 1u) * nx) xb_add(&bar[XB_TOPGEN], 1u);
+            else XB_SPIN(xb_ld(&bar[XB_TOPGEN]) == tg, bar);
+            __builtin_amdgcn_fence(__ATOMIC_ACQUIRE, "agent");
+            xb_add(&bar[XB_XGEN(b.x)], 1u);
+            asm volatile("s_waitcnt vmcnt(0)" ::: "memory");
+        } else {
+            XB_SPIN(xb_ld(&bar[XB_XGEN(b.x)]) == gen, bar);
+            __builtin_amdgcn_fence(__ATOMIC_ACQUIRE, "agent");
+            asm volatile("s_waitcnt vmcnt(0)" ::: "memory");
+        }
+    }
+    __syncthreads();
+}
+
 struct Args { const void* in[25]; float* out; unsigned char* ws; };
 __device__ __forceinline__ int launder(int v) { asm volatile("" : "+v"(v)); return v; }
 
@@ -562,24 +637,70 @@
     const int G = gridDim.x, bx = blockIdx.x;
     const int vcu = (G % 8 == 0) ? (bx % 8) * (G / 8) + bx / 8 : bx;
     const int gw = vcu * NWAVES + wave, NGW = G * NWAVES;
-    unsigned char* ws = args.ws;
-    const float* x = (const float*)args.in[0]; const int* positions = (const int*)args.in[1];
-    const float* ln_mix_g = (const float*)args.in[2]; const float* ln_mix_b = (const float*)args.in[3];
-    const float* ln_ffn_g = (const float*)args.in[4]; const float* ln_ffn_b = (const float*)args.in[5];
-    const float* w_ff1 = (const float*)args.in[6]; const float* w_ff2 = (const float*)args.in[7];
-    const float* lam_re = (const float*)args.in[8]; const float* lam_im = (const float*)args.in[9]; const float* log_dt = (const float*)args.in[10];
-    const float* b_re = (const float*)args.in[11]; const float* b_im = (const float*)args.in[12]; const float* c_re = (const float*)args.in[13]; const float* c_im = (const float*)args.in[14];
-    const float* ssm_d = (const float*)args.in[15]; const float* w_glu = (const float*)args.in[16]; const float* w_out = (const float*)args.in[17];
-    const float* kv_w_a = (const float*)args.in[18]; const float* kv_norm_g = (const float*)args.in[19]; const float* kv_w_b = (const float*)args.in[20];
-    const float* q_w_a = (const float*)args.in[21]; const float* q_norm_g = (const float*)args.in[22]; const float* q_w_b = (const float*)args.in[23]; const float* attn_w_o = (const float*)args.in[24];
-    float* R = args.out;
-    bf16* Wglu_t = (bf16*)(ws + WS_WGLU); bf16* Wout_t = (bf16*)(ws + WS_WOUT); bf16* W1_t = (bf16*)(ws + WS_W1); bf16* W2_t = (bf16*)(ws + WS_W2);
-    bf16* Wqkva_t = (bf16*)(ws + WS_WQKVA); bf16* Wkvb_t = (bf16*)(ws + WS_WKVB); bf16* Wqb_t = (bf16*)(ws + WS_WQB); bf16* Wo_t = (bf16*)(ws + WS_WO);
-    bf16* W1g = (bf16*)(ws + WS_W1G); bf16* Tg = (bf16*)(ws + WS_TG); float* Kbuf = (float*)(ws + WS_KBUF); float* AL = (float*)(ws + WS_AL);
-    bf16* Xg = (bf16*)(ws + WS_XG); float* Ebuf = (float*)(ws + WS_E); bf16* Yact = (bf16*)(ws + WS_YACT); bf16* Gb = (bf16*)(ws + WS_G);
-    bf16* Hb = (bf16*)(ws + WS_HB); bf16* HID = (bf16*)(ws + WS_HID);
-    float* CQKV = (float*)(ws + WS_CQKV); bf16* CKV = (bf16*)(ws + WS_CKV); bf16* CQ = (bf16*)(ws + WS_CQ); bf16* KR = (bf16*)(ws + WS_KR); float* CS = (float*)(ws + WS_CS);
-    bf16* KV = (bf16*)(ws + WS_KV); bf16* Qb = (bf16*)(ws + WS_Q); bf16* Ob = (bf16*)(ws + WS_O);
+    volatile LAS unsigned* MISC = (volatile LAS unsigned*)(ldsl + MISC_OFF);
+    if (tid < 16) MISC[tid] = 0u;
+    if (tid == 0) {
+        volatile LAS unsigned long long* A = (volatile LAS unsigned long long*)(MISC + 16);
+#pragma unroll
+        for (int i = 0; i < 25; ++i) A[i] = (unsigned long long)args.in[i];
+        A[25] = (unsigned long long)args.out; A[26] = (unsigned long long)args.ws;
+    }
+    if (bx == 0) { unsigned* barw0 = (unsigned*)args.ws; for (int i = tid; i < XCD_BAR_WORDS; i += NWAVES * 64) __hip_atomic_store(barw0 + i, 0u, __ATOMIC_RELAXED, __HIP_MEMORY_SCOPE_AGENT); }
+    __syncthreads();
+#define ARGF(i) ((const float*)argp(MISC, (i)))
+#define WSP(T, off) ((T*)((unsigned char*)argp(MISC, 26) + (off)))
+#define x_in ARGF(0)
+#define positions ((const int*)argp(MISC, 1))
+#define ln_mix_g ARGF(2)
+#define ln_mix_b ARGF(3)
+#define ln_ffn_g ARGF(4)
+#define ln_ffn_b ARGF(5)
+#define w_ff1 ARGF(6)
+#define w_ff2 ARGF(7)
+#define lam_re ARGF(8)
+#define lam_im ARGF(9)
+#define log_dt ARGF(10)
+#define b_re ARGF(11)
+#define b_im ARGF(12)
+#define c_re ARGF(13)
+#define c_im ARGF(14)
+#define ssm_d ARGF(15)
+#define w_glu ARGF(16)
+#define w_out ARGF(17)
+#define kv_w_a ARGF(18)
+#define kv_norm_g ARGF(19)
+#define kv_w_b ARGF(20)
+#define q_w_a ARGF(21)
+#define q_norm_g ARGF(22)
+#define q_w_b ARGF(23)
+#define attn_w_o ARGF(24)
+#define R ((float*)argp(MISC, 25))
+#define Wglu_t WSP(bf16, WS_WGLU)
+#define Wout_t WSP(bf16, WS_WOUT)
+#define W1_t WSP(bf16, WS_W1)
+#define W2_t WSP(bf16, WS_W2)
+#define Wqkva_t WSP(bf16, WS_WQKVA)
+#define Wkvb_t WSP(bf16, WS_WKVB)
+#define Wqb_t WSP(bf16, WS_WQB)
+#define Wo_t WSP(bf16, WS_WO)
+#define W1g WSP(bf16, WS_W1G)
+#define Tg WSP(bf16, WS_TG)
+#define Kbuf WSP(float, WS_KBUF)
+#define AL WSP(float, WS_AL)
+#define Xg WSP(bf16, WS_XG)
+#define Ebuf WSP(float, WS_E)
+#define Yact WSP(bf16, WS_YACT)
+#define Gb WSP(bf16, WS_G)
+#define Hb WSP(bf16, WS_HB)
+#define HID WSP(bf16, WS_HID)
+#define CQKV WSP(float, WS_CQKV)
+#define CKV WSP(bf16, WS_CKV)
+#define CQ WSP(bf16, WS_CQ)
+#define KR WSP(bf16, WS_KR)
+#define CS WSP(float, WS_CS)
+#define KV WSP(bf16, WS_KV)
+#define Qb WSP(bf16, WS_Q)
+#define Ob WSP(bf16, WS_O)
 
     {
         const int lane = launder(lane0);
@@ -656,7 +777,7 @@
             }
         }
         for (int tok = gw; tok < M; tok += NGW) {
-            const f32x4* src = (const f32x4*)(x + (size_t)tok * D + lane * 16);
+            const f32x4* src = (const f32x4*)(x_in + (size_t)tok * D + lane * 16);
             const f32x4 v0 = src[0], v1 = src[1], v2 = src[2], v3 = src[3];
             v4u o0, o1; o0.x = pk2(v0.x, v0.y); o0.y = pk2(v0.z, v0.w); o0.z = pk2(v1.x, v1.y); o0.w = pk2(v1.z, v1.w);
             o1.x = pk2(v2.x, v2.y); o1.y = pk2(v2.z, v2.w); o1.z = pk2(v3.x, v3.y); o1.w = pk2(v3.z, v3.w);
@@ -665,6 +786,7 @@
         }
     }
     grid.sync();
+    { const XcdBarrier xb0 = xcd_barrier_post((unsigned*)argp(MISC, 26), MISC + 8); if (tid == 0) MISC[10] = xb0.x; }
     {
         pg8::Gemm g{Xg, W1g, 512, XG_LD, 512, (unsigned)(256 * XG_LD * 2), (unsigned)(128 * 512 * 2)};
         pg8::BatchOrder S; S.init(NG, 4, 1, G, bx);
@@ -682,7 +804,7 @@
             }
         }
     }
-    grid.sync();
+    xcd_barrier(MISC);
     if (wave < 2) {
         const int item = bx * 2 + wave;
         if (item < NG * BATCH) {
@@ -701,28 +823,28 @@
             }
         }
     }
-    grid.sync();
+    xcd_barrier(MISC);
     {
         pg8::Gemm g{Xg, Tg, XG_LD, XG_LD, XG_LD, (unsigned)(256 * XG_LD * 2), (unsigned)(256 * XG_LD * 2)};
         pg8::BatchOrder S; S.init(NG, 4, 2, G, bx);
         pg8::EpiS3 E{Yact};
         pg8::gemm_phase<pg8::EpiS3, pg8::BatchOrder, true>(ldsl, g, S, E);
     }
-    grid.sync();
+    xcd_barrier(MISC);
     {
         pg8::Gemm g{Yact, Wglu_t, 1024, 1024, 1024, (unsigned)(256 * 1024 * 2), (unsigned)(256 * 1024 * 2)};
         pg8::StaticOrder S; S.init(M, 2048, G, bx);
         pg8::EpiGlu E{Gb, 1024};
         pg8::gemm_phase<pg8::EpiGlu, pg8::StaticOrder, true>(ldsl, g, S, E);
     }
-    grid.sync();
+    xcd_barrier(MISC);
     {
         pg8::Gemm g{Gb, Wout_t, 1024, 1024, 1024, (unsigned)(256 * 1024 * 2), (unsigned)(256 * 1024 * 2)};
         pg8::StaticOrder S; S.init(M, 1024, G, bx);
-        pg8::EpiRes E{x, R, 1024, DN_ALPHA};
+        pg8::EpiRes E{x_in, R, 1024, DN_ALPHA};
         pg8::gemm_phase<pg8::EpiRes, pg8::StaticOrder, true>(ldsl, g, S, E);
     }
-    grid.sync();
+    xcd_barrier(MISC);
 #pragma unroll
     for (int layer = 0; layer < 2; ++layer) {
         if (layer == 1) {
@@ -732,7 +854,7 @@
                 pg8::EpiF32 E{CQKV, 768};
                 pg8::gemm_phase<pg8::EpiF32, pg8::StaticOrder, true>(ldsl, g, S, E);
             }
-            grid.sync();
+            xcd_barrier(MISC);
             const int lane = launder(lane0);
             for (int tok = gw; tok < M; tok += NGW) {
                 const float* row = CQKV + (size_t)tok * 768;
@@ -756,7 +878,7 @@
                     KR[(size_t)tok * 64 + lane] = (bf16)f2bf(x1 * cs - x2 * sn); KR[(size_t)tok * 64 + 32 + lane] = (bf16)f2bf(x1 * sn + x2 * cs);
                 }
             }
-            grid.sync();
+            xcd_barrier(MISC);
             {
                 pg8::Gemm g{CKV, Wkvb_t, 256, 256, 256, (unsigned)(256 * 256 * 2), (unsigned)(256 * 256 * 2)};
                 pg8::StaticOrder S; S.init(M, 2048, G, bx);
@@ -775,41 +897,100 @@
                 pg8::EpiQ E{Qb, CS};
                 pg8::gemm_phase<pg8::EpiQ, pg8::StaticOrder, true>(ldsl, g, S, E);
             }
-            grid.sync();
+            xcd_barrier(MISC);
             {
                 const att::Tensors T{(const att::bf16*)Qb, (const att::bf16*)KV, (const att::bf16*)KR, (att::bf16*)Ob};
-                att::attn_phase((char*)lds, T, G, vcu);
+#pragma nounroll
+                for (int rep_ = 0; rep_ < (PROBE == 1 ? 2 : 1); ++rep_) { if (rep_) xcd_barrier(MISC); att::attn_phase((char*)lds, T, G, vcu); }
             }
-            grid.sync();
+            xcd_barrier(MISC);
+#if PROBE == 2
+            for (int i_ = 0; i_ < 20; ++i_) xcd_barrier(MISC);
+#endif
             {
                 pg8::Gemm g{Ob, Wo_t, 1024, 1024, 1024, (unsigned)(256 * 1024 * 2), (unsigned)(256 * 1024 * 2)};
                 pg8::StaticOrder S; S.init(M, 1024, G, bx);
                 pg8::EpiRes E{R, R, 1024, DN_ALPHA};
                 pg8::gemm_phase<pg8::EpiRes, pg8::StaticOrder, true>(ldsl, g, S, E);
             }
-            grid.sync();
+            xcd_barrier(MISC);
         }
         { const int lane = launder(lane0); for (int m = gw; m < M; m += NGW) ln_row(R + (size_t)m * D, Hb + (size_t)m * D, ln_mix_g + layer * D, ln_mix_b + layer * D, lane); }
-        grid.sync();
+        xcd_barrier(MISC);
         {
             pg8::Gemm g{Hb, W1_t + (size_t)layer * 4096 * 1024, 1024, 1024, 1024, (unsigned)(256 * 1024 * 2), (unsigned)(256 * 1024 * 2)};
             pg8::StaticOrder S; S.init(M, 4096, G, bx);
             pg8::EpiBf16<1> E{HID, 4096, 128};
-            pg8::gemm_phase<pg8::EpiBf16<1>, pg8::StaticOrder, true>(ldsl, g, S, E);
+#pragma nounroll
+            for (int rep_ = 0; rep_ < (PROBE == 3 ? 2 : 1); ++rep_) { if (rep_) xcd_barrier(MISC); pg8::gemm_phase<pg8::EpiBf16<1>, pg8::StaticOrder, true>(ldsl, g, S, E); }
         }
-        grid.sync();
+        xcd_barrier(MISC);
         {
             pg8::Gemm g{HID, W2_t + (size_t)layer * 1024 * 4096, 4096, 4096, 4096, (unsigned)(256 * 4096 * 2), (unsigned)(256 * 4096 * 2)};
             pg8::StaticOrder S; S.init(M, 1024, G, bx);
             pg8::EpiRes E{R, R, 1024, DN_ALPHA};
             pg8::gemm_phase<pg8::EpiRes, pg8::StaticOrder, true>(ldsl, g, S, E);
         }
-        grid.sync();
+        xcd_barrier(MISC);
         { const int lane = launder(lane0); for (int m = gw; m < M; m += NGW) ln_row(R + (size_t)m * D, layer == 0 ? Hb + (size_t)m * D : (bf16*)nullptr, ln_ffn_g + layer * D, ln_ffn_b + layer * D, lane); }
-        if (layer == 0) grid.sync();
-    }
-}
-
+        if (layer == 0) xcd_barrier(MISC);
+    }
+}
+
+#undef ARGF
+#undef WSP
+#undef x_in
+#undef positions
+#undef ln_mix_g
+#undef ln_mix_b
+#undef ln_ffn_g
+#undef ln_ffn_b
+#undef w_ff1
+#undef w_ff2
+#undef lam_re
+#undef lam_im
+#undef log_dt
+#undef b_re
+#undef b_im
+#undef c_re
+#undef c_im
+#undef ssm_d
+#undef w_glu
+#undef w_out
+#undef kv_w_a
+#undef kv_norm_g
+#undef kv_w_b
+#undef q_w_a
+#undef q_norm_g
+#undef q_w_b
+#undef attn_w_o
+#undef R
+#undef Wglu_t
+#undef Wout_t
+#undef W1_t
+#undef W2_t
+#undef Wqkva_t
+#undef Wkvb_t
+#undef Wqb_t
+#undef Wo_t
+#undef W1g
+#undef Tg
+#undef Kbuf
+#undef AL
+#undef Xg
+#undef Ebuf
+#undef Yact
+#undef Gb
+#undef Hb
+#undef HID
+#undef CQKV
+#undef CKV
+#undef CQ
+#undef KR
+#undef CS
+#undef KV
+#undef Qb
+#undef Ob
 extern "C" void kernel_launch(void* const* d_in, const int* in_sizes, int n_in, void* d_out, int out_size, void* d_ws, size_t ws_size, hipStream_t stream) {
     static int grid = 0;
     if (grid == 0) {
```

Result: faster. 2.625 ms (-10.6%).
